# Performance work log

Hardware: AMD Instinct MI355X
Metric: run time of the kernel (lower is better)

The kernel has to match this reference:

```python
"""Bidirectional hybrid encoder trunk: DEPTH pre-RMSNorm residual layers, each a single parallel-branch mixer sub-layer.
Per layer: h = RMSNorm(x); one combined input projection h @ w_in is partitioned into
  A: dilated sliding-window attention (3 head groups with (window, dilation) = (128,1), (512,4), (2048,16), 8 heads x 128 each,
     64 strided keys per side + self, outputs of the groups combined per position/head by their softmax denominators)
  B: Hyena order-2 operator (3 width-3 centred-conv projections v, x1, x2; two implicit long filters per channel and direction,
     FFT convolution, forward + backward direction summed)
  C: differential attention (8 heads, two softmax maps per head, learned lambda, per-head RMSNorm), dense over all keys in 128-query blocks
  plus a SiLU gate path per branch and three per-channel sigmoid merge gates.
Each branch output * SiLU(gate path) is projected to D_MODEL, merged by its sigmoid gate, summed, then one output projection.
A T5 bucketed relative-position bias table (shared by all layers) is added to the logits of mixers A and C.
Input x: (BATCH, SEQ, D_MODEL) float32. Output: (BATCH, SEQ, D_MODEL).
"""
import math
import jax, jax.numpy as jnp
from jax import lax
import numpy as np

D_MODEL = 2048
BATCH = 1
SEQ = 8192
DEPTH = 4

BRANCH_WIDTH = 1024
N_BRANCH = 3
DIL_PAIRS = ((128, 1), (512, 4), (2048, 16))
N_DIL_GROUPS = 3
A_HEADS = 8
A_HEAD_DIM = 128
HY_BANDS = 16
HY_EMB_DIM = 1 + 2 * HY_BANDS
HY_FFN = 64
HY_ORDER = 2
HY_SHORT = 3
HY_TARGET = 1e-2
HY_FAST_PCT = 0.3
HY_SLOW_PCT = 1.5
C_HEADS = 8
C_QK_DIM = 64
C_V_DIM = 128
Q_BLOCK = 128
N_BUCKETS = 32
REL_MAX_DIST = 1024
N_BIAS_HEADS = N_DIL_GROUPS * A_HEADS + C_HEADS
NORM_EPS = 1e-6
NEG = -1e30

A_QKV_COLS = N_DIL_GROUPS * 3 * A_HEADS * A_HEAD_DIM
B_IN_COLS = (HY_ORDER + 1) * BRANCH_WIDTH
C_QKV_COLS = 2 * 2 * C_HEADS * C_QK_DIM + C_HEADS * C_V_DIM
MERGE_COLS = N_BRANCH * D_MODEL
COL_SIZES = (A_QKV_COLS, BRANCH_WIDTH, B_IN_COLS, BRANCH_WIDTH, C_QKV_COLS, BRANCH_WIDTH, MERGE_COLS)
IN_COLS = int(sum(COL_SIZES))
SPLITS = [int(s) for s in np.cumsum(COL_SIZES)[:-1]]


def rms_norm(x, g):
    xf = x.astype(jnp.float32)
    y = xf * lax.rsqrt(jnp.mean(xf * xf, axis=-1, keepdims=True) + NORM_EPS)
    return (y * g.astype(jnp.float32)).astype(x.dtype)


def t5_bucket(rel):
    """T5 bidirectional bucket of rel = key_pos - query_pos (int32)."""
    nb = N_BUCKETS // 2
    max_exact = nb // 2
    ret = (rel > 0).astype(jnp.int32) * nb
    n = jnp.abs(rel)
    nf = jnp.maximum(n, 1).astype(jnp.float32)
    large = max_exact + (jnp.log(nf / max_exact) / math.log(REL_MAX_DIST / max_exact) * (nb - max_exact)).astype(jnp.int32)
    large = jnp.minimum(large, nb - 1)
    return ret + jnp.where(n < max_exact, n, large)


def dilated_group(q, k, v, bias_tab, dil, reach):
    """q,k,v: (B,S,H,hd). Each query attends to positions i + dil*j, |j| <= reach.
    Keys are gathered by stride (residue classes mod dil), then banded blocks of size reach.
    Returns output (B,S,H,hd) and log-denominator (B,S,H)."""
    B, S, H, hd = q.shape
    n = S // dil
    blk = reach
    nb = -(-n // blk)
    n_pad = nb * blk

    def split_res(t):
        return t.reshape(B, n, dil, H, hd).transpose(0, 2, 3, 1, 4)

    qs, ks, vs = split_res(q), split_res(k), split_res(v)
    qb = jnp.pad(qs, ((0, 0), (0, 0), (0, 0), (0, n_pad - n), (0, 0))).reshape(B, dil, H, nb, blk, hd)

    def band(t):
        tp = jnp.pad(t, ((0, 0), (0, 0), (0, 0), (blk, n_pad - n + blk), (0, 0)))
        tb = tp.reshape(B, dil, H, nb + 2, blk, hd)
        return jnp.concatenate([tb[:, :, :, :-2], tb[:, :, :, 1:-1], tb[:, :, :, 2:]], axis=4)

    kb, vb = band(ks), band(vs)
    t_idx = jnp.arange(blk)[:, None]
    u_idx = jnp.arange(3 * blk)[None, :]
    rel = u_idx - blk - t_idx
    m_k = jnp.arange(nb)[:, None, None] * blk - blk + u_idx
    valid = (jnp.abs(rel) <= reach)[None] & (m_k >= 0) & (m_k < n)
    bias = bias_tab[t5_bucket(rel * dil)].astype(jnp.float32).transpose(2, 0, 1)
    scale = 1.0 / math.sqrt(hd)
    logits = jnp.einsum('bdhnqc,bdhnkc->bdhnqk', qb, kb, preferred_element_type=jnp.float32) * scale
    logits = jnp.where(valid[None, None, None], logits + bias[None, None, :, None], NEG)
    lse = jax.nn.logsumexp(logits, axis=-1)
    p = jnp.exp(logits - lse[..., None])
    o = jnp.einsum('bdhnqk,bdhnkc->bdhnqc', p.astype(v.dtype), vb)
    o = o.reshape(B, dil, H, n_pad, hd)[:, :, :, :n].transpose(0, 3, 1, 2, 4).reshape(B, S, H, hd)
    lse = lse.reshape(B, dil, H, n_pad)[..., :n].transpose(0, 3, 1, 2).reshape(B, S, H)
    return o, lse


def diff_attention(q, k, v, lam, bias_tab):
    """q,k: (B,S,H,2,dq); v: (B,S,H,dv); lam scalar; bias_tab (N_BUCKETS,H). Dense bidirectional, 128-query blocks."""
    B, S, H, _, dq = q.shape
    nqb = S // Q_BLOCK
    qb = q.reshape(B, nqb, Q_BLOCK, H, 2, dq).transpose(1, 0, 2, 3, 4, 5)
    kpos = jnp.arange(S)
    scale = 1.0 / math.sqrt(dq)

    def one_block(args):
        qblk, bi = args
        qpos = bi * Q_BLOCK + jnp.arange(Q_BLOCK)
        bias = bias_tab[t5_bucket(kpos[None, :] - qpos[:, None])].astype(jnp.float32).transpose(2, 0, 1)
        logits = jnp.einsum('bqhcd,bkhcd->bhcqk', qblk, k, preferred_element_type=jnp.float32) * scale
        p = jax.nn.softmax(logits + bias[None, :, None], axis=-1)
        a = p[:, :, 0] - lam * p[:, :, 1]
        return jnp.einsum('bhqk,bkhd->bqhd', a.astype(v.dtype), v)

    o = lax.map(one_block, (qb, jnp.arange(nqb)))
    return o.transpose(1, 0, 2, 3, 4).reshape(B, S, H, v.shape[-1])


def short_conv(u, w):
    """Centred depthwise conv of width HY_SHORT. u: (B,S,C), w: (HY_SHORT,C)."""
    C = u.shape[-1]
    pad = HY_SHORT // 2
    return lax.conv_general_dilated(u, w[:, None, :].astype(u.dtype), window_strides=(1,), padding=((pad, pad),),
                                    dimension_numbers=('NWC', 'WIO', 'NWC'), feature_group_count=C)


def hyena_filters(L, w1, b1, freq, w2, b2, w3):
    """Implicit filters for positions 0..L-1: (L, HY_ORDER, 2 directions, BRANCH_WIDTH) float32."""
    f32 = jnp.float32
    t = jnp.linspace(0.0, 1.0, L, dtype=f32)[:, None]
    w = 2.0 * math.pi * jnp.arange(L, dtype=f32)[:, None] / L
    fb = jnp.linspace(1e-4, HY_BANDS - 1, HY_BANDS, dtype=f32)[None]
    z = jnp.concatenate([t, jnp.cos(fb * w), -jnp.sin(fb * w)], axis=-1)
    freq = freq.astype(f32)
    hid = jnp.sin(freq[0] * (z @ w1.astype(f32) + b1.astype(f32)))
    hid = jnp.sin(freq[1] * (hid @ w2.astype(f32) + b2.astype(f32)))
    h = (hid @ w3.astype(f32)).reshape(L, HY_ORDER, 2, BRANCH_WIDTH)
    max_decay = math.log(HY_TARGET) / HY_FAST_PCT
    min_decay = math.log(HY_TARGET) / HY_SLOW_PCT
    deltas = jnp.linspace(min_decay, max_decay, BRANCH_WIDTH, dtype=f32)
    decay = jnp.exp(-t * jnp.abs(deltas)[None])
    return h * decay[:, None, None, :]


def fft_conv(z, h):
    """One-sided long convolution y[t] = sum_{s<=t} h[t-s] z[s]. z: (B,L,C) f32, h: (L,C) f32."""
    L = z.shape[1]
    n = 2 * L
    Z = jnp.fft.rfft(z, n=n, axis=1)
    Hf = jnp.fft.rfft(h, n=n, axis=0)
    return jnp.fft.irfft(Z * Hf[None], n=n, axis=1)[:, :L]


def bidir_long_conv(z, h_fwd, h_bwd, skip):
    zf = z.astype(jnp.float32)
    y = fft_conv(zf, h_fwd) + jnp.flip(fft_conv(jnp.flip(zf, 1), h_bwd), 1) + skip.astype(jnp.float32) * zf
    return y.astype(z.dtype)


def setup_inputs(seed: int = 0) -> dict:
    key = jax.random.key(seed)
    ks = jax.random.split(key, 20)
    f32 = jnp.float32
    nrm = lambda k, shape, s: jax.random.normal(k, shape, f32) * s
    return {
        "x": nrm(ks[0], (BATCH, SEQ, D_MODEL), 1.0),
        "norm_g": 1.0 + nrm(ks[1], (DEPTH, D_MODEL), 0.02),
        "final_g": 1.0 + nrm(ks[2], (D_MODEL,), 0.02),
        "w_in": nrm(ks[3], (DEPTH, D_MODEL, IN_COLS), D_MODEL ** -0.5),
        "merge_b": nrm(ks[4], (DEPTH, N_BRANCH, D_MODEL), 0.02),
        "rel_bias": nrm(ks[5], (N_BUCKETS, N_BIAS_HEADS), 0.2),
        "hy_conv": nrm(ks[6], (DEPTH, HY_SHORT, B_IN_COLS), HY_SHORT ** -0.5),
        "hy_w1": nrm(ks[7], (DEPTH, HY_EMB_DIM, HY_FFN), HY_EMB_DIM ** -0.5),
        "hy_b1": nrm(ks[8], (DEPTH, HY_FFN), 0.1),
        "hy_freq": 1.0 + nrm(ks[9], (DEPTH, 2, HY_FFN), 0.05),
        "hy_w2": nrm(ks[10], (DEPTH, HY_FFN, HY_FFN), HY_FFN ** -0.5),
        "hy_b2": nrm(ks[11], (DEPTH, HY_FFN), 0.1),
        "hy_w3": nrm(ks[12], (DEPTH, HY_FFN, HY_ORDER * 2 * BRANCH_WIDTH), 0.05 * HY_FFN ** -0.5),
        "hy_skip": nrm(ks[13], (DEPTH, HY_ORDER, BRANCH_WIDTH), 0.5),
        "diff_lam": nrm(ks[14], (DEPTH, 4, C_QK_DIM), 0.1),
        "diff_g": 1.0 + nrm(ks[15], (DEPTH, C_V_DIM), 0.02),
        "w_proj": nrm(ks[16], (DEPTH, N_BRANCH, BRANCH_WIDTH, D_MODEL), BRANCH_WIDTH ** -0.5),
        "w_out": nrm(ks[17], (DEPTH, D_MODEL, D_MODEL), D_MODEL ** -0.5),
    }


def reference(x, norm_g, final_g, w_in, merge_b, rel_bias, hy_conv, hy_w1, hy_b1, hy_freq, hy_w2, hy_b2, hy_w3,
              hy_skip, diff_lam, diff_g, w_proj, w_out):
    B, S, _ = x.shape
    W = BRANCH_WIDTH
    for l in range(DEPTH):
        h = rms_norm(x, norm_g[l])
        proj = h @ w_in[l]
        a_qkv, a_gate, b_in, b_gate, c_qkv, c_gate, merge = jnp.split(proj, SPLITS, axis=-1)

        a_qkv = a_qkv.reshape(B, S, N_DIL_GROUPS, 3, A_HEADS, A_HEAD_DIM)
        outs, lses = [], []
        for g, (win, dil) in enumerate(DIL_PAIRS):
            o_g, lse_g = dilated_group(a_qkv[:, :, g, 0], a_qkv[:, :, g, 1], a_qkv[:, :, g, 2],
                                       rel_bias[:, g * A_HEADS:(g + 1) * A_HEADS], dil, win // (2 * dil))
            outs.append(o_g)
            lses.append(lse_g)
        wts = jax.nn.softmax(jnp.stack(lses), axis=0)
        a_out = jnp.einsum('gbsh,gbshd->bshd', wts, jnp.stack(outs).astype(jnp.float32)).astype(x.dtype)
        a_out = a_out.reshape(B, S, W) * jax.nn.silu(a_gate)

        u = short_conv(b_in, hy_conv[l])
        v, x1, x2 = jnp.split(u, 3, axis=-1)
        filt = hyena_filters(S, hy_w1[l], hy_b1[l], hy_freq[l], hy_w2[l], hy_b2[l], hy_w3[l])
        z = v
        for o, gate in enumerate((x1, x2)):
            z = gate * bidir_long_conv(z, filt[:, o, 0], filt[:, o, 1], hy_skip[l, o])
        b_out = z * jax.nn.silu(b_gate)

        qk_w = 2 * C_HEADS * C_QK_DIM
        cq = c_qkv[..., :qk_w].reshape(B, S, C_HEADS, 2, C_QK_DIM)
        ck = c_qkv[..., qk_w:2 * qk_w].reshape(B, S, C_HEADS, 2, C_QK_DIM)
        cv = c_qkv[..., 2 * qk_w:].reshape(B, S, C_HEADS, C_V_DIM)
        lam_init = 0.8 - 0.6 * math.exp(-0.3 * l)
        dl = diff_lam[l].astype(jnp.float32)
        lam = jnp.exp(jnp.sum(dl[0] * dl[1])) - jnp.exp(jnp.sum(dl[2] * dl[3])) + lam_init
        c_o = diff_attention(cq, ck, cv, lam, rel_bias[:, N_DIL_GROUPS * A_HEADS:])
        c_o = rms_norm(c_o, diff_g[l]) * (1.0 - lam_init)
        c_out = c_o.reshape(B, S, W) * jax.nn.silu(c_gate)

        branches = jnp.stack([a_out, b_out, c_out], axis=2)
        proj_b = jnp.einsum('bsnw,nwd->bsnd', branches, w_proj[l])
        gates = jax.nn.sigmoid(merge.reshape(B, S, N_BRANCH, D_MODEL) + merge_b[l])
        y = jnp.sum(gates * proj_b, axis=2)
        x = x + y @ w_out[l]
    return rms_norm(x, final_g)
```

## Files before the change

kernel.hip:

```cpp
#include <hip/hip_runtime.h>
#include <hip/hip_cooperative_groups.h>
#include <cstdio>
namespace cg = cooperative_groups;
#define DI __device__ __forceinline__
#define LAS __attribute__((address_space(3)))
typedef unsigned short bf16_t;
typedef short bf16x8 __attribute__((ext_vector_type(8)));
typedef short s16x4 __attribute__((ext_vector_type(4)));
typedef float f32x4 __attribute__((ext_vector_type(4)));
typedef float f32x16 __attribute__((ext_vector_type(16)));
typedef float f32x2 __attribute__((ext_vector_type(2)));
typedef float cf __attribute__((ext_vector_type(2)));
typedef __bf16 bf16x2n __attribute__((ext_vector_type(2)));
typedef unsigned u32x2 __attribute__((ext_vector_type(2)));
typedef unsigned u32x4 __attribute__((ext_vector_type(4)));

DI unsigned pk2(float lo, float hi) { f32x2 v = {lo, hi}; return __builtin_bit_cast(unsigned, __builtin_convertvector(v, bf16x2n)); }
DI float bflo(unsigned u) { return __uint_as_float(u << 16); }
DI float bfhi(unsigned u) { return __uint_as_float(u & 0xffff0000u); }
DI float silu_f(float x) { return x * __builtin_amdgcn_rcpf(1.0f + __expf(-x)); }
DI float sigm_f(float x) { return __builtin_amdgcn_rcpf(1.0f + __expf(-x)); }

DI int tidx() { int t = threadIdx.x; asm volatile("" : "+v"(t)); return t; }

constexpr int S = 8192, D = 2048, NIN = 24576, DEPTH = 4;
constexpr int C_AGATE = 9216, C_BIN = 10240, C_BGATE = 13312, C_CQKV = 14336, C_CGATE = 17408, C_MERGE = 18432;
constexpr float LOG2E = 1.4426950408889634f;
constexpr int NTHR = 512, NWAVES = 8;
constexpr int LDS_MAIN = 143360, LDS_AUX = 16384, LDS_BYTES = LDS_MAIN + LDS_AUX;

constexpr size_t WS_WIN  = 0;
constexpr size_t WS_WPR  = WS_WIN  + (size_t)DEPTH * NIN * D * 2;
constexpr size_t WS_WOUT = WS_WPR  + (size_t)DEPTH * 3 * D * 1024 * 2;
constexpr size_t WS_SPEC = WS_WOUT + (size_t)DEPTH * D * D * 2;
constexpr size_t WS_HID2 = WS_SPEC + (size_t)DEPTH * 2 * 512 * 8208 * 16;
constexpr size_t WS_BIAS = WS_HID2 + (size_t)DEPTH * S * 64 * 4;
constexpr size_t WS_X    = WS_BIAS + 524288;
constexpr size_t WS_H    = WS_X    + (size_t)S * D * 4;
constexpr size_t WS_PROJ = WS_H    + (size_t)S * D * 2;
constexpr size_t WS_BINT = WS_PROJ + (size_t)S * NIN * 2;
constexpr size_t WS_VTA  = WS_BINT + (size_t)3072 * S * 4;
constexpr size_t WS_VTC  = WS_VTA  + (size_t)3 * 1024 * S * 2;
constexpr size_t WS_OA   = WS_VTC  + (size_t)1024 * S * 2;
constexpr size_t WS_LSEA = WS_OA   + (size_t)3 * S * 1024 * 4;
constexpr size_t WS_Z2T  = WS_LSEA + (size_t)3 * S * 8 * 4;
constexpr size_t WS_BR   = WS_Z2T  + (size_t)1024 * S * 4;
constexpr size_t WS_YF   = WS_BR   + (size_t)3 * S * 1024 * 2;
constexpr size_t WS_YB   = WS_YF   + (size_t)S * D * 4;
constexpr size_t WS_CTMP = WS_YB   + (size_t)S * D * 2;
constexpr size_t WS_BAR  = WS_CTMP + (size_t)S * 1024 * 4;
constexpr size_t WS_TT   = WS_BAR + 16384;
constexpr size_t WS_END  = WS_TT + (size_t)DEPTH * 4096 * S * 4;

struct Params {
    const float* in[18];
    float* out;
    unsigned char* ws;
    int ph_lo, ph_hi;
};
enum { I_X = 0, I_NORMG, I_FINALG, I_WIN, I_MERGEB, I_RELB, I_HYCONV, I_HYW1, I_HYB1, I_HYFREQ, I_HYW2, I_HYB2, I_HYW3, I_HYSKIP, I_DLAM, I_DG, I_WPROJ, I_WOUT };

namespace pg8 {
constexpr int BM = 256, BK = 64, HALF = 128, HTB = HALF * BK * 2, NXCD = 8, WGM = 8;
DI int lds_byte(int r, int c) { const int st = (r >> 4) * 2 + (c >> 5), rr = r & 15, cc = c & 31, ob = rr * 64 + cc * 2; return st * 1024 + (ob ^ (((ob >> 9) & 1) << 5)); }
DI void stage_rc(int b, int& R, int& C) { const int st = b / 1024, sb = b % 1024, swz = sb ^ (((sb >> 9) & 1) << 5); R = (st >> 1) * 16 + swz / 64; C = (st & 1) * 32 + (swz % 64) / 2; }
DI int perm32(int rho) { const int n = rho >> 4, i = rho & 15; return 8 * (i >> 2) + 4 * n + (i & 3); }
struct Unit { int pm, pn; };
struct Gemm { const bf16_t* A; const bf16_t* Bt; int M, N, K; };
struct StaticOrder {
    int nM, nN, nwg, G, c;
    DI void init(int M, int N, int G_, int c_) { nM = M / BM; nN = N / BM; nwg = nM * nN; G = G_; c = c_; }
    DI bool next(int i, Unit& u) const {
        const long L = (long)i * G + c; if (L >= nwg) return false;
        int wgid = (int)L; { const int q = nwg / NXCD, r = nwg % NXCD, xcd = wgid % NXCD, off = wgid / NXCD; wgid = (xcd < r ? xcd * (q + 1) : r * (q + 1) + (xcd - r) * q) + off; }
        const int nig = WGM * nN, gid = wgid / nig, fm = gid * WGM, gsz = (nM - fm) < WGM ? (nM - fm) : WGM;
        u.pm = fm + ((wgid % nig) % gsz); u.pn = (wgid % nig) / gsz; return true;
    }
};
template <class Epi, class Sched>
DI void gemm_phase(LAS unsigned char* lds, const Gemm g, const Sched& S, const Epi& E) {
    const int tid = tidx(), wid = __builtin_amdgcn_readfirstlane(tid >> 6), lane = tid & 63, wr = wid >> 2, wc = wid & 3, fr = lane & 15, fq = lane >> 4;
    const int K = g.K, nt = K / BK;
    unsigned voffA[2], voffB[2];
#pragma unroll
    for (int i = 0; i < 2; ++i) { int R, C; stage_rc(tid * 16 + i * 8192, R, C); const int Rb = Epi::PERM ? ((R & ~31) + perm32(R & 31)) : R; voffA[i] = (unsigned)(R * K + C) * 2u; voffB[i] = (unsigned)(Rb * K + C) * 2u; }
    const size_t kstep = (size_t)(BK * 2);
    const size_t hstep = (size_t)HALF * K * 2;
    const size_t tstep = 2 * hstep;
    const unsigned ldsw = (unsigned)wid * 1024u;
    const int aoff = lds_byte(wr * 64 + fr, fq * 8), boff = lds_byte(wc * 32 + fr, fq * 8);
#define PG8_SA(b, h) (((b) * 2 + (h)) * HTB)
#define PG8_SB(b, h) ((4 + (b) * 2 + (h)) * HTB)
#define PG8_STAGE(bufoff, gbase, voff) do { _Pragma("unroll") for (int _i = 0; _i < 2; ++_i) \
        __builtin_amdgcn_global_load_lds((const unsigned*)((const char*)(gbase) + (voff)[_i]), (LAS unsigned*)(lds + (bufoff) + ldsw + _i * 8192), 16, 0, 0); } while (0)
#define PG8_LDA(dst, b, h) do { _Pragma("unroll") for (int m = 0; m < 4; ++m) _Pragma("unroll") for (int k = 0; k < 2; ++k) dst[m][k] = *(const LAS bf16x8*)(lds + PG8_SA(b, h) + aoff + m * 2048 + k * 1024); } while (0)
#define PG8_LDB(dst, b, h) do { _Pragma("unroll") for (int n = 0; n < 2; ++n) _Pragma("unroll") for (int k = 0; k < 2; ++k) dst[n][k] = *(const LAS bf16x8*)(lds + PG8_SB(b, h) + boff + n * 2048 + k * 1024); } while (0)
#define PG8_MMA(ai, bj, At, Bt) do { __builtin_amdgcn_s_setprio(1); _Pragma("unroll") for (int m = 0; m < 4; ++m) _Pragma("unroll") for (int n = 0; n < 2; ++n) _Pragma("unroll") for (int k = 0; k < 2; ++k) \
        acc[ai][bj][m][n] = __builtin_amdgcn_mfma_f32_16x16x32_bf16(Bt[n][k], At[m][k], acc[ai][bj][m][n], 0, 0, 0); __builtin_amdgcn_s_setprio(0); } while (0)
#define PG8_WAIT_V(n) asm volatile("s_waitcnt vmcnt(" #n ")" ::: "memory")
#define PG8_WAIT_L(n) asm volatile("s_waitcnt lgkmcnt(" #n ")" ::: "memory")
#define PG8_BAR __builtin_amdgcn_s_barrier()
#define PG8_SCHED __builtin_amdgcn_sched_barrier(0)
    Unit cur, nxt; int ui = 0;
    if (!S.next(0, cur)) return;
    f32x4 acc[2][2][4][2];
#pragma unroll
    for (int a = 0; a < 2; ++a)
#pragma unroll
        for (int b = 0; b < 2; ++b)
#pragma unroll
            for (int m = 0; m < 4; ++m)
#pragma unroll
                for (int n = 0; n < 2; ++n) acc[a][b][m][n] = (f32x4){0.f, 0.f, 0.f, 0.f};
    bf16x8 At[4][2], B0[2][2], B1[2][2];
    const char* cA = (const char*)g.A + (size_t)cur.pm * tstep; const char* cB = (const char*)g.Bt + (size_t)cur.pn * tstep;
    PG8_STAGE(PG8_SB(0, 0), cB, voffB); PG8_STAGE(PG8_SA(0, 0), cA, voffA); PG8_STAGE(PG8_SB(0, 1), cB + hstep, voffB); PG8_STAGE(PG8_SA(0, 1), cA + hstep, voffA);
    if (wr == 1) PG8_BAR;
    PG8_WAIT_V(4); PG8_BAR;
    PG8_STAGE(PG8_SB(1, 0), cB + kstep, voffB); PG8_STAGE(PG8_SA(1, 0), cA + kstep, voffA); PG8_STAGE(PG8_SB(1, 1), cB + hstep + kstep, voffB);
    PG8_WAIT_V(6); PG8_BAR;
    for (;;) {
        const bool has_next = S.next(ui + 1, nxt);
        const char* nA = has_next ? (const char*)g.A + (size_t)nxt.pm * tstep : cA; const char* nB = has_next ? (const char*)g.Bt + (size_t)nxt.pn * tstep : cB;
        for (int t = 0; t < nt; t += 2) {
            const bool last = (t == nt - 2);
            const char* a1 = cA + (size_t)(t + 1) * kstep;
            const char* a2 = last ? nA : cA + (size_t)(t + 2) * kstep; const char* b2 = last ? nB : cB + (size_t)(t + 2) * kstep;
            const char* a3 = a2 + kstep; const char* b3 = b2 + kstep;
            PG8_LDB(B0, 0, 0); PG8_SCHED; PG8_LDA(At, 0, 0); PG8_STAGE(PG8_SA(1, 1), a1 + hstep, voffA);
            PG8_WAIT_L(8); PG8_BAR; PG8_WAIT_L(0); PG8_MMA(0, 0, At, B0); PG8_BAR; PG8_SCHED;
            PG8_LDB(B1, 0, 1); PG8_STAGE(PG8_SB(0, 0), b2, voffB);
            PG8_BAR; PG8_WAIT_L(0); PG8_MMA(0, 1, At, B1); PG8_BAR;
            PG8_LDA(At, 0, 1); PG8_STAGE(PG8_SA(0, 0), a2, voffA);
            PG8_BAR; PG8_WAIT_L(0); PG8_MMA(1, 0, At, B0); PG8_BAR; PG8_SCHED;
            PG8_STAGE(PG8_SB(0, 1), b2 + hstep, voffB);
            PG8_WAIT_V(6); PG8_BAR; PG8_MMA(1, 1, At, B1); PG8_BAR;
            PG8_LDB(B0, 1, 0); PG8_SCHED; PG8_LDA(At, 1, 0); PG8_STAGE(PG8_SA(0, 1), a2 + hstep, voffA);
            PG8_WAIT_L(8); PG8_BAR; PG8_WAIT_L(0); PG8_MMA(0, 0, At, B0); PG8_BAR; PG8_SCHED;
            PG8_LDB(B1, 1, 1); PG8_STAGE(PG8_SB(1, 0), b3, voffB);
            PG8_BAR; PG8_WAIT_L(0); PG8_MMA(0, 1, At, B1); PG8_BAR;
            PG8_LDA(At, 1, 1); PG8_STAGE(PG8_SA(1, 0), a3, voffA);
            PG8_BAR; PG8_WAIT_L(0); PG8_MMA(1, 0, At, B0); PG8_BAR; PG8_SCHED;
            PG8_STAGE(PG8_SB(1, 1), b3 + hstep, voffB);
            PG8_WAIT_V(6); PG8_BAR; PG8_MMA(1, 1, At, B1); PG8_BAR;
        }
        E(acc, cur, wr, wc, fr, fq);
        if (!has_next) break;
#pragma unroll
        for (int a = 0; a < 2; ++a)
#pragma unroll
            for (int b = 0; b < 2; ++b)
#pragma unroll
                for (int m = 0; m < 4; ++m)
#pragma unroll
                    for (int n = 0; n < 2; ++n) acc[a][b][m][n] = (f32x4){0.f, 0.f, 0.f, 0.f};
        cur = nxt; cA = nA; cB = nB; ++ui;
    }
    PG8_WAIT_V(0);
    if (wr == 0) PG8_BAR;
    PG8_BAR;
#undef PG8_SA
#undef PG8_SB
#undef PG8_STAGE
#undef PG8_LDA
#undef PG8_LDB
#undef PG8_MMA
#undef PG8_WAIT_V
#undef PG8_WAIT_L
#undef PG8_BAR
#undef PG8_SCHED
}
}

struct EpiIn {
    static constexpr bool PERM = true;
    bf16_t* proj; bf16_t* vta; bf16_t* vtc; float* bint; LAS unsigned char* tlds;
    DI void operator()(const f32x4 (&acc)[2][2][4][2], const pg8::Unit& u, int wr, int wc, int fr, int fq) const {
        const int colt = u.pn * 256;
        int kind = 0;
        if (colt < C_AGATE) { if ((colt % 3072) >= 2048) kind = 1; }
        else if (colt >= C_BIN && colt < C_BGATE) kind = 2;
        else if (colt >= C_CQKV + 2048 && colt < C_CGATE) kind = 3;
        const int row0 = u.pm * 256 + wr * 64 + fr, col0 = colt + wc * 32 + 8 * fq;
        if (kind == 0) {
#pragma unroll
            for (int ai = 0; ai < 2; ++ai)
#pragma unroll
                for (int m = 0; m < 4; ++m) { bf16_t* rp = proj + (size_t)(row0 + ai * 128 + m * 16) * NIN + col0;
#pragma unroll
                    for (int bj = 0; bj < 2; ++bj) { const f32x4 a = acc[ai][bj][m][0], b = acc[ai][bj][m][1];
                        u32x4 o = {pk2(a[0], a[1]), pk2(a[2], a[3]), pk2(b[0], b[1]), pk2(b[2], b[3])}; *(u32x4*)(rp + bj * 128) = o; } }
        } else if (kind == 1 && colt >= 2 * 3072) {
            bf16_t* base = vta + (ptrdiff_t)(2 * 1024 - 2 * 3072 - 2048) * (ptrdiff_t)S;
#pragma unroll
            for (int ai = 0; ai < 2; ++ai) { const int prow = fr * (S >> 4) + ((u.pm * 256 + ai * 128 + wr * 64) >> 4);
#pragma unroll
                for (int bj = 0; bj < 2; ++bj)
#pragma unroll
                    for (int n = 0; n < 2; ++n)
#pragma unroll
                        for (int e = 0; e < 4; ++e) { u32x2 o = {pk2(acc[ai][bj][0][n][e], acc[ai][bj][1][n][e]), pk2(acc[ai][bj][2][n][e], acc[ai][bj][3][n][e])};
                            *(u32x2*)(base + (ptrdiff_t)(col0 + bj * 128 + n * 4 + e) * (ptrdiff_t)S + prow) = o; } }
        } else {
            const int lane = fr + 16 * fq, wave = wr * 4 + wc;
            LAS float* tl = (LAS float*)(tlds + wave * 2304);
            const int cl = lane >> 1, hs = lane & 1;
            const int colg = colt + wc * 32 + cl;
#pragma unroll
            for (int ai = 0; ai < 2; ++ai)
#pragma unroll
                for (int bj = 0; bj < 2; ++bj)
#pragma unroll
                    for (int m = 0; m < 4; ++m) {
                        const int rowb = u.pm * 256 + ai * 128 + wr * 64 + m * 16;
#pragma unroll
                        for (int n = 0; n < 2; ++n)
#pragma unroll
                            for (int e = 0; e < 4; ++e) tl[(8 * fq + 4 * n + e) * 17 + fr] = acc[ai][bj][m][n][e];
                        __builtin_amdgcn_wave_barrier();
                        const LAS float* tc = tl + cl * 17;
                        const int col = colg + bj * 128;
                        if (kind == 2) {
                            f32x4 o0 = {tc[8 * hs], tc[8 * hs + 1], tc[8 * hs + 2], tc[8 * hs + 3]}, o1 = {tc[8 * hs + 4], tc[8 * hs + 5], tc[8 * hs + 6], tc[8 * hs + 7]};
                            float* bp = bint + (size_t)(col - C_BIN) * S + rowb + 8 * hs;
                            *(f32x4*)bp = o0; *(f32x4*)(bp + 4) = o1;
                        } else if (kind == 3) {
                            u32x4 o = {pk2(tc[4 * hs], tc[4 * hs + 1]), pk2(tc[4 * hs + 2], tc[4 * hs + 3]), pk2(tc[8 + 4 * hs], tc[9 + 4 * hs]), pk2(tc[10 + 4 * hs], tc[11 + 4 * hs])};
                            *(u32x4*)(vtc + (size_t)(col - (C_CQKV + 2048)) * S + rowb + 8 * hs) = o;
                        } else if (colt < 3072) {
                            u32x4 o = {pk2(tc[8 * hs], tc[8 * hs + 1]), pk2(tc[8 * hs + 2], tc[8 * hs + 3]), pk2(tc[8 * hs + 4], tc[8 * hs + 5]), pk2(tc[8 * hs + 6], tc[8 * hs + 7])};
                            *(u32x4*)(vta + (size_t)(col - 2048) * S + rowb + 8 * hs) = o;
                        } else {
#pragma unroll
                            for (int k = 0; k < 2; ++k) { const int res = 2 * hs + k;
                                u32x2 o = {pk2(tc[res], tc[res + 4]), pk2(tc[res + 8], tc[res + 12])};
                                *(u32x2*)(vta + (size_t)(1024 + col - 3072 - 2048) * S + res * (S >> 2) + (rowb >> 2)) = o; }
                        }
                        __builtin_amdgcn_wave_barrier();
                    }
        }
    }
};
struct ProjOrder {
    pg8::StaticOrder so;
    DI bool next(int i, pg8::Unit& u) const { pg8::Unit b; if (!so.next(i / 3, b)) return false; const int nb = i % 3; u.pm = b.pm + 32 * nb; u.pn = b.pn + 8 * nb; return true; }
};
struct EpiProj {   static constexpr bool PERM = false;
    const bf16_t* proj; const float* mb; float* yf; bf16_t* yb;
    DI void operator()(const f32x4 (&acc)[2][2][4][2], const pg8::Unit& u, int wr, int wc, int fr, int fq) const {
        const int nb = u.pm >> 5;
        const int row0 = (u.pm & 31) * 256 + wr * 64 + fr, col0 = (u.pn & 7) * 256 + wc * 32 + 4 * fq;
        f32x4 b4[2][2];
#pragma unroll
        for (int bj = 0; bj < 2; ++bj)
#pragma unroll
            for (int n = 0; n < 2; ++n) b4[bj][n] = *(const f32x4*)(mb + nb * D + col0 + bj * 128 + n * 16);
#pragma unroll
        for (int ai = 0; ai < 2; ++ai)
#pragma unroll
            for (int mp = 0; mp < 2; ++mp) {
                u32x2 mg[2][2][2]; f32x4 yv[2][2][2];
#pragma unroll
                for (int mi = 0; mi < 2; ++mi) { const int row = row0 + ai * 128 + (2 * mp + mi) * 16;
#pragma unroll
                    for (int bj = 0; bj < 2; ++bj)
#pragma unroll
                        for (int n = 0; n < 2; ++n) { const int col = col0 + bj * 128 + n * 16;
                            mg[mi][bj][n] = *(const u32x2*)(proj + (size_t)row * NIN + C_MERGE + nb * D + col);
                            if (nb > 0) yv[mi][bj][n] = *(const f32x4*)(yf + (size_t)row * D + col); else yv[mi][bj][n] = (f32x4){0.f, 0.f, 0.f, 0.f}; } }
#pragma unroll
                for (int mi = 0; mi < 2; ++mi) { const int m = 2 * mp + mi; const int row = row0 + ai * 128 + m * 16;
#pragma unroll
                    for (int bj = 0; bj < 2; ++bj)
#pragma unroll
                        for (int n = 0; n < 2; ++n) { const int col = col0 + bj * 128 + n * 16; const f32x4 a = acc[ai][bj][m][n]; const u32x2 g2 = mg[mi][bj][n]; const f32x4 bb = b4[bj][n];
                            f32x4 v = yv[mi][bj][n];
                            v[0] += a[0] * sigm_f(bflo(g2[0]) + bb[0]); v[1] += a[1] * sigm_f(bfhi(g2[0]) + bb[1]);
                            v[2] += a[2] * sigm_f(bflo(g2[1]) + bb[2]); v[3] += a[3] * sigm_f(bfhi(g2[1]) + bb[3]);
                            if (nb < 2) *(f32x4*)(yf + (size_t)row * D + col) = v;
                            else { u32x2 o = {pk2(v[0], v[1]), pk2(v[2], v[3])}; *(u32x2*)(yb + (size_t)row * D + col) = o; } } }
            }
    }
};
struct EpiOut {   static constexpr bool PERM = false;
    const float* xold; float* xnew;
    DI void operator()(const f32x4 (&acc)[2][2][4][2], const pg8::Unit& u, int wr, int wc, int fr, int fq) const {
        const int row0 = u.pm * 256 + wr * 64 + fr, col0 = u.pn * 256 + wc * 32 + 4 * fq;
#pragma unroll
        for (int ai = 0; ai < 2; ++ai)
#pragma unroll
            for (int mp = 0; mp < 2; ++mp) {
                f32x4 xv[2][2][2];
#pragma unroll
                for (int mi = 0; mi < 2; ++mi)
#pragma unroll
                    for (int bj = 0; bj < 2; ++bj)
#pragma unroll
                        for (int n = 0; n < 2; ++n) xv[mi][bj][n] = *(const f32x4*)(xold + (size_t)(row0 + ai * 128 + (2 * mp + mi) * 16) * D + col0 + bj * 128 + n * 16);
#pragma unroll
                for (int mi = 0; mi < 2; ++mi)
#pragma unroll
                    for (int bj = 0; bj < 2; ++bj)
#pragma unroll
                        for (int n = 0; n < 2; ++n) *(f32x4*)(xnew + (size_t)(row0 + ai * 128 + (2 * mp + mi) * 16) * D + col0 + bj * 128 + n * 16) = xv[mi][bj][n] + acc[ai][bj][2 * mp + mi][n];
            }
    }
};
DI float wave_sum(float v) {
#pragma unroll
    for (int o = 1; o < 64; o <<= 1) v += __shfl_xor(v, o);
    return v;
}
DI int crow(int reg, int h) { return (reg & 3) + 8 * (reg >> 2) + 4 * h; }
DI bf16x8 pack8(const f32x16& x, const int s) {
    u32x4 p;
    p[0] = pk2(x[8 * s + 0], x[8 * s + 1]); p[1] = pk2(x[8 * s + 2], x[8 * s + 3]);
    p[2] = pk2(x[8 * s + 4], x[8 * s + 5]); p[3] = pk2(x[8 * s + 6], x[8 * s + 7]);
    return __builtin_bit_cast(bf16x8, p);
}
#define MFMA32(a, b, c) __builtin_amdgcn_mfma_f32_32x32x16_bf16((a), (b), (c), 0, 0, 0)

DI void transpose_item(const float* Wsrc, int K, int N, bf16_t* WT, LAS float* scr, int item, int lane) {
    const int nblk = N / 64, kb = item / nblk, nb = item % nblk, k0 = 64 * kb, n0 = 64 * nb;
    const int lr = lane >> 4, lc = (lane & 15) * 4;
    f32x4 v[16];
#pragma unroll
    for (int i = 0; i < 16; ++i) v[i] = *(const f32x4*)(Wsrc + (size_t)(k0 + 4 * i + lr) * N + n0 + lc);
#pragma unroll
    for (int i = 0; i < 16; ++i) { LAS float* d = scr + (4 * i + lr) * 65 + lc; d[0] = v[i][0]; d[1] = v[i][1]; d[2] = v[i][2]; d[3] = v[i][3]; }
    __builtin_amdgcn_wave_barrier();
    const int c = lane & 7;
#pragma unroll
    for (int j = 0; j < 8; ++j) { const int n = (lane >> 3) + 8 * j; const LAS float* s = scr + (8 * c) * 65 + n;
        u32x4 o; o[0] = pk2(s[0 * 65], s[1 * 65]); o[1] = pk2(s[2 * 65], s[3 * 65]); o[2] = pk2(s[4 * 65], s[5 * 65]); o[3] = pk2(s[6 * 65], s[7 * 65]);
        *(u32x4*)(WT + (size_t)(n0 + n) * K + k0 + 8 * c) = o; }
    __builtin_amdgcn_wave_barrier();
}
DI int t5_bucket(int rel) {
    const int ret = rel > 0 ? 16 : 0; const int n = rel < 0 ? -rel : rel;
    const float nf = (float)(n > 1 ? n : 1);
    int large = 8 + (int)(logf(nf / 8.0f) / 4.852030263919617f * 8.0f);
    large = large < 15 ? large : 15;
    return ret + (n < 8 ? n : large);
}
DI void phase_prologue(const Params& p, LAS unsigned char* lds) {
    const int tid = tidx(), wave = tid >> 6, lane = tid & 63;
    const int gw = blockIdx.x * NWAVES + wave, NGW = gridDim.x * NWAVES;
    LAS float* scr = (LAS float*)(lds + wave * 16640);
    bf16_t* win_t = (bf16_t*)(p.ws + WS_WIN); bf16_t* wpr_t = (bf16_t*)(p.ws + WS_WPR); bf16_t* wout_t = (bf16_t*)(p.ws + WS_WOUT);
    constexpr int IT_IN = (D / 64) * (NIN / 64), IT_PR = (1024 / 64) * (D / 64), IT_OUT = (D / 64) * (D / 64);
    constexpr int TOT = DEPTH * IT_IN + DEPTH * 3 * IT_PR + DEPTH * IT_OUT;
    for (int it = gw; it < TOT; it += NGW) {
        int r = it;
        if (r < DEPTH * IT_IN) { const int l = r / IT_IN; transpose_item(p.in[I_WIN] + (size_t)l * D * NIN, D, NIN, win_t + (size_t)l * NIN * D, scr, r % IT_IN, lane); continue; }
        r -= DEPTH * IT_IN;
        if (r < DEPTH * 3 * IT_PR) { const int l = r / IT_PR; transpose_item(p.in[I_WPROJ] + (size_t)l * 1024 * D, 1024, D, wpr_t + (size_t)l * D * 1024, scr, r % IT_PR, lane); continue; }
        r -= DEPTH * 3 * IT_PR;
        { const int l = r / IT_OUT; transpose_item(p.in[I_WOUT] + (size_t)l * D * D, D, D, wout_t + (size_t)l * D * D, scr, r % IT_OUT, lane); }
    }
    float* bias = (float*)(p.ws + WS_BIAS);
    for (int i = blockIdx.x * NTHR + tid; i < 32 * 2049; i += gridDim.x * NTHR) {
        const int hd = i / 2049, rel = (i % 2049) - 1024;
        bias[i] = p.in[I_RELB][t5_bucket(rel) * 32 + hd] * LOG2E;
    }
    __syncthreads();
    LAS float* zemb = (LAS float*)lds;
    LAS float* h1 = (LAS float*)(lds + 2048);
    float* hid2 = (float*)(p.ws + WS_HID2);
    for (int rb = blockIdx.x; rb < S / 8; rb += gridDim.x) {
        const int rl = tid >> 6, j = tid & 63, i = rb * 8 + rl;
        if (j < 33) {
            float z;
            if (j == 0) z = (float)i / 8191.0f;
            else { const int k = (j - 1) & 15; const float fb = 1e-4f + (float)k * ((15.0f - 1e-4f) / 15.0f); const float w = 6.283185307179586f * (float)i / 8192.0f; const float a = fb * w; z = (j <= 16) ? cosf(a) : -sinf(a); }
            zemb[rl * 36 + j] = z;
        }
        __syncthreads();
        for (int l = 0; l < DEPTH; ++l) {
            float a1 = p.in[I_HYB1][l * 64 + j];
            for (int e = 0; e < 33; ++e) a1 += zemb[rl * 36 + e] * p.in[I_HYW1][(l * 33 + e) * 64 + j];
            h1[rl * 64 + j] = sinf(p.in[I_HYFREQ][(l * 2 + 0) * 64 + j] * a1);
            __syncthreads();
            float a2 = p.in[I_HYB2][l * 64 + j];
            for (int e = 0; e < 64; ++e) a2 += h1[rl * 64 + e] * p.in[I_HYW2][(l * 64 + e) * 64 + j];
            hid2[((size_t)l * S + i) * 64 + j] = sinf(p.in[I_HYFREQ][(l * 2 + 1) * 64 + j] * a2);
            __syncthreads();
        }
    }
}


DI void split8(const f32x4 a, const f32x4 b, bf16x8& hi, bf16x8& lo) {
    u32x4 h, l2;
    h[0] = pk2(a[0], a[1]); h[1] = pk2(a[2], a[3]); h[2] = pk2(b[0], b[1]); h[3] = pk2(b[2], b[3]);
    l2[0] = pk2(a[0] - bflo(h[0]), a[1] - bfhi(h[0])); l2[1] = pk2(a[2] - bflo(h[1]), a[3] - bfhi(h[1]));
    l2[2] = pk2(b[0] - bflo(h[2]), b[1] - bfhi(h[2])); l2[3] = pk2(b[2] - bflo(h[3]), b[3] - bfhi(h[3]));
    hi = __builtin_bit_cast(bf16x8, h); lo = __builtin_bit_cast(bf16x8, l2);
}
DI void phase_tgen(const Params& p) {
    const int tid = tidx(), wave = tid >> 6, lane = tid & 63, r = lane & 31, hh = lane >> 5;
    float* tt = (float*)(p.ws + WS_TT);
    for (int it = blockIdx.x * NWAVES + wave; it < DEPTH * 128 * 4; it += gridDim.x * NWAVES) {
        const int l = it >> 9, cb = (it >> 2) & 127, rc = it & 3;
        const float* w3 = p.in[I_HYW3] + (size_t)l * 64 * 4096 + cb * 32 + r;
        bf16x8 ahi[4], alo[4];
#pragma unroll
        for (int ks = 0; ks < 4; ++ks) {
            f32x4 a, b;
#pragma unroll
            for (int j = 0; j < 4; ++j) { a[j] = w3[(size_t)(16 * ks + 8 * hh + j) * 4096]; b[j] = w3[(size_t)(16 * ks + 8 * hh + 4 + j) * 4096]; }
            split8(a, b, ahi[ks], alo[ks]);
        }
        const float* hid2 = (const float*)(p.ws + WS_HID2) + (size_t)l * S * 64;
        f32x4 ha[4], hb[4];
        { const float* hr = hid2 + (size_t)(rc * 2048 + r) * 64 + 8 * hh;
#pragma unroll
          for (int ks = 0; ks < 4; ++ks) { ha[ks] = *(const f32x4*)(hr + 16 * ks); hb[ks] = *(const f32x4*)(hr + 16 * ks + 4); } }
#pragma unroll 1
        for (int rb = 0; rb < 64; ++rb) {
            const int i0 = rc * 2048 + rb * 32;
            bf16x8 bhi[4], blo[4];
#pragma unroll
            for (int ks = 0; ks < 4; ++ks) split8(ha[ks], hb[ks], bhi[ks], blo[ks]);
            if (rb + 1 < 64) { const float* hr = hid2 + (size_t)(i0 + 32 + r) * 64 + 8 * hh;
#pragma unroll
                for (int ks = 0; ks < 4; ++ks) { ha[ks] = *(const f32x4*)(hr + 16 * ks); hb[ks] = *(const f32x4*)(hr + 16 * ks + 4); } }
            f32x16 acc;
#pragma unroll
            for (int i = 0; i < 16; ++i) acc[i] = 0.f;
#pragma unroll
            for (int ks = 0; ks < 4; ++ks) { acc = MFMA32(ahi[ks], bhi[ks], acc); acc = MFMA32(ahi[ks], blo[ks], acc); acc = MFMA32(alo[ks], bhi[ks], acc); }
            float* tp = tt + ((size_t)l * 4096 + cb * 32) * S + i0 + r;
#pragma unroll
            for (int reg = 0; reg < 16; ++reg) tp[(size_t)crow(reg, hh) * S] = acc[reg];
        }
    }
}

#define XI(i) ((i) + ((i) >> 4) + ((i) >> 8))
DI cf cmul(cf a, cf b) {
    cf t, r;
    asm("v_pk_mul_f32 %0, %1, %2 op_sel:[0,0] op_sel_hi:[0,1]" : "=v"(t) : "v"(a), "v"(b));
    asm("v_pk_fma_f32 %0, %1, %2, %3 op_sel:[1,1,0] op_sel_hi:[1,0,1] neg_lo:[0,1,0]" : "=v"(r) : "v"(a), "v"(b), "v"(t));
    return r;
}
DI cf twid(float frac) { float c = __builtin_amdgcn_cosf(frac), s = __builtin_amdgcn_sinf(frac); asm volatile("s_nop 1" : "+v"(c), "+v"(s)); return (cf){c, -s}; }
DI cf twidc(float frac) { float c = __builtin_amdgcn_cosf(frac), s = __builtin_amdgcn_sinf(frac); asm volatile("s_nop 1" : "+v"(c), "+v"(s)); return (cf){c, s}; }
DI void fwd4(cf& a0, cf& a1, cf& a2, cf& a3) {
    const cf s02 = a0 + a2, d02 = a0 - a2, s13 = a1 + a3, d13 = a1 - a3;
    a0 = s02 + s13; a2 = s02 - s13;
    a1 = (cf){d02.x + d13.y, d02.y - d13.x};
    a3 = (cf){d02.x - d13.y, d02.y + d13.x};
}
DI void inv4(cf& b0, cf& b1, cf& b2, cf& b3) {
    const cf s02 = b0 + b2, d02 = b0 - b2, s13 = b1 + b3, d13 = b1 - b3;
    b0 = s02 + s13; b2 = s02 - s13;
    b1 = (cf){d02.x - d13.y, d02.y + d13.x};
    b3 = (cf){d02.x + d13.y, d02.y - d13.x};
}
template <int LOGM> DI void fwd_r4_pass(LAS cf* X, int tid) {
    asm volatile("" : "+v"(tid));
    constexpr int M = 1 << LOGM, q = M >> 2;
#pragma unroll 2
    for (int t = tid; t < 4096; t += NTHR) {
        const int j = t & (q - 1), base = (t >> (LOGM - 2)) * M + j;
        constexpr int QP = (q >= 256) ? (q + (q >> 4) + (q >> 8)) : ((q == 16) ? 17 : 1);
        LAS cf* xp = X + XI(base);
        cf a0 = xp[0], a1 = xp[QP], a2 = xp[2 * QP], a3 = xp[3 * QP];
        fwd4(a0, a1, a2, a3);
        const cf w1 = twid((float)j * (1.0f / M)), w2 = cmul(w1, w1), w3 = cmul(w2, w1);
        xp[0] = a0; xp[QP] = cmul(a1, w1); xp[2 * QP] = cmul(a2, w2); xp[3 * QP] = cmul(a3, w3);
    }
}
template <int LOGM> DI void inv_r4_pass(LAS cf* X, int tid) {
    asm volatile("" : "+v"(tid));
    constexpr int M = 1 << LOGM, q = M >> 2;
#pragma unroll 2
    for (int t = tid; t < 4096; t += NTHR) {
        const int j = t & (q - 1), base = (t >> (LOGM - 2)) * M + j;
        const cf w1 = twidc((float)j * (1.0f / M)), w2 = cmul(w1, w1), w3 = cmul(w2, w1);
        constexpr int QP = (q >= 256) ? (q + (q >> 4) + (q >> 8)) : ((q == 16) ? 17 : 1);
        LAS cf* xp = X + XI(base);
        cf b0 = xp[0], b1 = cmul(xp[QP], w1), b2 = cmul(xp[2 * QP], w2), b3 = cmul(xp[3 * QP], w3);
        inv4(b0, b1, b2, b3);
        xp[0] = b0; xp[QP] = b1; xp[2 * QP] = b2; xp[3 * QP] = b3;
    }
}
template <int LOGM> DI void fwd16(cf (&v)[16], int j) {
    constexpr int M = 1 << LOGM, q = M >> 4;
#pragma unroll
    for (int n = 0; n < 4; ++n) {
        fwd4(v[n], v[n + 4], v[n + 8], v[n + 12]);
        const cf w1 = twid((float)(j + n * q) * (1.0f / M)), w2 = cmul(w1, w1), w3 = cmul(w2, w1);
        v[n + 4] = cmul(v[n + 4], w1); v[n + 8] = cmul(v[n + 8], w2); v[n + 12] = cmul(v[n + 12], w3);
    }
    const cf u1 = twid((float)j * (4.0f / M)), u2 = cmul(u1, u1), u3 = cmul(u2, u1);
#pragma unroll
    for (int m = 0; m < 4; ++m) {
        fwd4(v[4 * m], v[4 * m + 1], v[4 * m + 2], v[4 * m + 3]);
        v[4 * m + 1] = cmul(v[4 * m + 1], u1); v[4 * m + 2] = cmul(v[4 * m + 2], u2); v[4 * m + 3] = cmul(v[4 * m + 3], u3);
    }
}
template <int LOGM> DI void inv16(cf (&v)[16], int j) {
    constexpr int M = 1 << LOGM, q = M >> 4;
    const cf u1 = twidc((float)j * (4.0f / M)), u2 = cmul(u1, u1), u3 = cmul(u2, u1);
#pragma unroll
    for (int m = 0; m < 4; ++m) {
        v[4 * m + 1] = cmul(v[4 * m + 1], u1); v[4 * m + 2] = cmul(v[4 * m + 2], u2); v[4 * m + 3] = cmul(v[4 * m + 3], u3);
        inv4(v[4 * m], v[4 * m + 1], v[4 * m + 2], v[4 * m + 3]);
    }
#pragma unroll
    for (int n = 0; n < 4; ++n) {
        const cf w1 = twidc((float)(j + n * q) * (1.0f / M)), w2 = cmul(w1, w1), w3 = cmul(w2, w1);
        v[n + 4] = cmul(v[n + 4], w1); v[n + 8] = cmul(v[n + 8], w2); v[n + 12] = cmul(v[n + 12], w3);
        inv4(v[n], v[n + 4], v[n + 8], v[n + 12]);
    }
}
template <int LOGM> DI void fwd_r16_pass(LAS cf* X, int tid) {
    asm volatile("" : "+v"(tid));
    constexpr int M = 1 << LOGM, q = M >> 4;
#pragma unroll 1
    for (int t = tid; t < 1024; t += NTHR) {
        const int j = t & (q - 1), base = (t >> (LOGM - 4)) * M + j;
        constexpr int QP = (q >= 256) ? (q + (q >> 4) + (q >> 8)) : ((q == 16) ? 17 : 1);
        LAS cf* xp = X + XI(base);
        cf v[16];
#pragma unroll
        for (int n = 0; n < 16; ++n) v[n] = xp[n * QP];
        fwd16<LOGM>(v, j);
#pragma unroll
        for (int n = 0; n < 16; ++n) xp[n * QP] = v[n];
    }
}
template <int LOGM> DI void inv_r16_pass(LAS cf* X, int tid) {
    asm volatile("" : "+v"(tid));
    constexpr int M = 1 << LOGM, q = M >> 4;
#pragma unroll 1
    for (int t = tid; t < 1024; t += NTHR) {
        const int j = t & (q - 1), base = (t >> (LOGM - 4)) * M + j;
        constexpr int QP = (q >= 256) ? (q + (q >> 4) + (q >> 8)) : ((q == 16) ? 17 : 1);
        LAS cf* xp = X + XI(base);
        cf v[16];
#pragma unroll
        for (int n = 0; n < 16; ++n) v[n] = xp[n * QP];
        inv16<LOGM>(v, j);
#pragma unroll
        for (int n = 0; n < 16; ++n) xp[n * QP] = v[n];
    }
}
DI int rev4(int pp) { const unsigned br = __brev((unsigned)pp) >> 18; return (int)(((br & 0x2AAAu) >> 1) | ((br & 0x1555u) << 1)); }
DI void fft_forward(LAS cf* X, int tid) {
    fwd_r4_pass<14>(X, tid); __syncthreads();
    fwd_r16_pass<12>(X, tid); __syncthreads();
    fwd_r16_pass<8>(X, tid); __syncthreads();
    fwd_r16_pass<4>(X, tid); __syncthreads();
}
constexpr int SPEC_STRIDE = 8208;
DI void fft_conv(LAS cf* X, const f32x4* spec, int tid) {
    fft_forward(X, tid);
#pragma unroll 8
    for (int r = 0; r < 16; ++r) {
        const int k = tid + NTHR * r; const int pp = rev4(k);
        const f32x4 sp = spec[k]; const cf P = (cf){sp[0], sp[1]}, Mq = (cf){sp[2], sp[3]};
        const cf z = X[XI(pp)];
        if (k == 0) { X[XI(pp)] = cmul(z, P) + cmul((cf){z.x, -z.y}, Mq); }
        else { const int pm = rev4(16384 - k); const cf zm = X[XI(pm)];
            const cf y = cmul(z, P) + cmul((cf){zm.x, -zm.y}, Mq);
            const cf t = cmul((cf){zm.x, -zm.y}, P) + cmul(z, Mq);
            X[XI(pp)] = y; X[XI(pm)] = (cf){t.x, -t.y}; }
    }
    if (tid == 0) { const int pp = rev4(8192); const f32x4 sp = spec[8192]; const cf z = X[XI(pp)]; X[XI(pp)] = cmul(z, (cf){sp[0], sp[1]}) + cmul((cf){z.x, -z.y}, (cf){sp[2], sp[3]}); }
    __syncthreads();
    inv_r16_pass<4>(X, tid); __syncthreads();
    inv_r16_pass<8>(X, tid); __syncthreads();
    inv_r16_pass<12>(X, tid); __syncthreads();
    inv_r4_pass<14>(X, tid); __syncthreads();
}


typedef _Float16 hc __attribute__((ext_vector_type(2)));
DI hc hcmul(hc a, hc b) { hc t, r;
    asm("v_pk_mul_f16 %0, %1, %2 op_sel:[0,0] op_sel_hi:[0,1]" : "=v"(t) : "v"(a), "v"(b));
    asm("v_pk_fma_f16 %0, %1, %2, %3 op_sel:[1,1,0] op_sel_hi:[1,0,1] neg_lo:[0,1,0]" : "=v"(r) : "v"(a), "v"(b), "v"(t)); return r; }
DI hc hadd_mi(hc a, hc b) { hc r; asm("v_pk_add_f16 %0, %1, %2 op_sel:[0,1] op_sel_hi:[1,0] neg_hi:[0,1]" : "=v"(r) : "v"(a), "v"(b)); return r; }
DI hc hadd_pi(hc a, hc b) { hc r; asm("v_pk_add_f16 %0, %1, %2 op_sel:[0,1] op_sel_hi:[1,0] neg_lo:[0,1]" : "=v"(r) : "v"(a), "v"(b)); return r; }
DI hc htwid(float frac) { float c = __builtin_amdgcn_cosf(frac), s = __builtin_amdgcn_sinf(frac); asm volatile("s_nop 1" : "+v"(c), "+v"(s)); return (hc){(_Float16)c, (_Float16)(-s)}; }
DI hc htwidc(float frac) { float c = __builtin_amdgcn_cosf(frac), s = __builtin_amdgcn_sinf(frac); asm volatile("s_nop 1" : "+v"(c), "+v"(s)); return (hc){(_Float16)c, (_Float16)s}; }
DI void hfwd4(hc& a0, hc& a1, hc& a2, hc& a3) {
    const hc s02 = a0 + a2, d02 = a0 - a2, s13 = a1 + a3, d13 = a1 - a3;
    a0 = s02 + s13; a2 = s02 - s13; a1 = hadd_mi(d02, d13); a3 = hadd_pi(d02, d13);
}
DI void hinv4(hc& b0, hc& b1, hc& b2, hc& b3) {
    const hc s02 = b0 + b2, d02 = b0 - b2, s13 = b1 + b3, d13 = b1 - b3;
    b0 = s02 + s13; b2 = s02 - s13; b1 = hadd_pi(d02, d13); b3 = hadd_mi(d02, d13);
}
template <int LOGM> DI void hfwd_r4_pass(LAS hc* X, int tid) {
    asm volatile("" : "+v"(tid));
    constexpr int M = 1 << LOGM, q = M >> 2;
#pragma unroll 8
    for (int t = tid; t < 4096; t += NTHR) {
        const int j = t & (q - 1), base = (t >> (LOGM - 2)) * M + j;
        constexpr int QP = (q >= 256) ? (q + (q >> 4) + (q >> 8)) : ((q == 16) ? 17 : 1);
        LAS hc* xp = X + XI(base);
        hc a0 = xp[0], a1 = xp[QP], a2 = xp[2 * QP], a3 = xp[3 * QP];
        hfwd4(a0, a1, a2, a3);
        const hc w1 = htwid((float)j * (1.0f / M)), w2 = hcmul(w1, w1), w3 = hcmul(w2, w1);
        xp[0] = a0; xp[QP] = hcmul(a1, w1); xp[2 * QP] = hcmul(a2, w2); xp[3 * QP] = hcmul(a3, w3);
    }
}
template <int LOGM> DI void hinv_r4_pass(LAS hc* X, int tid) {
    asm volatile("" : "+v"(tid));
    constexpr int M = 1 << LOGM, q = M >> 2;
#pragma unroll 8
    for (int t = tid; t < 4096; t += NTHR) {
        const int j = t & (q - 1), base = (t >> (LOGM - 2)) * M + j;
        const hc w1 = htwidc((float)j * (1.0f / M)), w2 = hcmul(w1, w1), w3 = hcmul(w2, w1);
        constexpr int QP = (q >= 256) ? (q + (q >> 4) + (q >> 8)) : ((q == 16) ? 17 : 1);
        LAS hc* xp = X + XI(base);
        hc b0 = xp[0], b1 = hcmul(xp[QP], w1), b2 = hcmul(xp[2 * QP], w2), b3 = hcmul(xp[3 * QP], w3);
        hinv4(b0, b1, b2, b3);
        xp[0] = b0; xp[QP] = b1; xp[2 * QP] = b2; xp[3 * QP] = b3;
    }
}
template <int LOGM> DI void hfwd16(hc (&v)[16], int j) {
    constexpr int M = 1 << LOGM, q = M >> 4;
#pragma unroll
    for (int n = 0; n < 4; ++n) {
        hfwd4(v[n], v[n + 4], v[n + 8], v[n + 12]);
        const hc w1 = htwid((float)(j + n * q) * (1.0f / M)), w2 = hcmul(w1, w1), w3 = hcmul(w2, w1);
        v[n + 4] = hcmul(v[n + 4], w1); v[n + 8] = hcmul(v[n + 8], w2); v[n + 12] = hcmul(v[n + 12], w3);
    }
    const hc u1 = htwid((float)j * (4.0f / M)), u2 = hcmul(u1, u1), u3 = hcmul(u2, u1);
#pragma unroll
    for (int m = 0; m < 4; ++m) {
        hfwd4(v[4 * m], v[4 * m + 1], v[4 * m + 2], v[4 * m + 3]);
        v[4 * m + 1] = hcmul(v[4 * m + 1], u1); v[4 * m + 2] = hcmul(v[4 * m + 2], u2); v[4 * m + 3] = hcmul(v[4 * m + 3], u3);
    }
}
template <int LOGM> DI void hinv16(hc (&v)[16], int j) {
    constexpr int M = 1 << LOGM, q = M >> 4;
    const hc u1 = htwidc((float)j * (4.0f / M)), u2 = hcmul(u1, u1), u3 = hcmul(u2, u1);
#pragma unroll
    for (int m = 0; m < 4; ++m) {
        v[4 * m + 1] = hcmul(v[4 * m + 1], u1); v[4 * m + 2] = hcmul(v[4 * m + 2], u2); v[4 * m + 3] = hcmul(v[4 * m + 3], u3);
        hinv4(v[4 * m], v[4 * m + 1], v[4 * m + 2], v[4 * m + 3]);
    }
#pragma unroll
    for (int n = 0; n < 4; ++n) {
        const hc w1 = htwidc((float)(j + n * q) * (1.0f / M)), w2 = hcmul(w1, w1), w3 = hcmul(w2, w1);
        v[n + 4] = hcmul(v[n + 4], w1); v[n + 8] = hcmul(v[n + 8], w2); v[n + 12] = hcmul(v[n + 12], w3);
        hinv4(v[n], v[n + 4], v[n + 8], v[n + 12]);
    }
}
template <int LOGM, bool FWD> DI void h_r16_pass(LAS hc* X, int tid) {
    asm volatile("" : "+v"(tid));
    constexpr int M = 1 << LOGM, q = M >> 4;
#pragma unroll
    for (int t = tid; t < 1024; t += NTHR) {
        const int j = t & (q - 1), base = (t >> (LOGM - 4)) * M + j;
        constexpr int QP = (q >= 256) ? (q + (q >> 4) + (q >> 8)) : ((q == 16) ? 17 : 1);
        LAS hc* xp = X + XI(base);
        hc v[16];
#pragma unroll
        for (int n = 0; n < 16; ++n) v[n] = xp[n * QP];
        if (FWD) hfwd16<LOGM>(v, j); else hinv16<LOGM>(v, j);
#pragma unroll
        for (int n = 0; n < 16; ++n) xp[n * QP] = v[n];
    }
}
DI void fft_conv_h(LAS hc* X, const f32x4* spec, int tid) {
    hfwd_r4_pass<14>(X, tid); __syncthreads();
    h_r16_pass<12, true>(X, tid); __syncthreads();
    h_r16_pass<8, true>(X, tid); __syncthreads();
    h_r16_pass<4, true>(X, tid); __syncthreads();
#pragma unroll 8
    for (int r = 0; r < 16; ++r) {
        const int k = tid + NTHR * r; const int pp = rev4(k);
        const f32x4 sp = spec[k]; const cf P = (cf){sp[0], sp[1]} * 256.0f, Mq = (cf){sp[2], sp[3]} * 256.0f;
        const hc zh = X[XI(pp)]; const cf z = (cf){(float)zh.x, (float)zh.y};
        if (k == 0) { const cf y = cmul(z, P) + cmul((cf){z.x, -z.y}, Mq); X[XI(pp)] = (hc){(_Float16)y.x, (_Float16)y.y}; }
        else { const int pm = rev4(16384 - k); const hc zmh = X[XI(pm)]; const cf zm = (cf){(float)zmh.x, (float)zmh.y};
            const cf y = cmul(z, P) + cmul((cf){zm.x, -zm.y}, Mq);
            const cf t = cmul((cf){zm.x, -zm.y}, P) + cmul(z, Mq);
            X[XI(pp)] = (hc){(_Float16)y.x, (_Float16)y.y}; X[XI(pm)] = (hc){(_Float16)t.x, (_Float16)(-t.y)}; }
    }
    if (tid == 0) { const int pp = rev4(8192); const f32x4 sp = spec[8192]; const hc zh = X[XI(pp)]; const cf z = (cf){(float)zh.x, (float)zh.y};
        const cf y = (cmul(z, (cf){sp[0], sp[1]}) + cmul((cf){z.x, -z.y}, (cf){sp[2], sp[3]})) * 256.0f; X[XI(pp)] = (hc){(_Float16)y.x, (_Float16)y.y}; }
    __syncthreads();
    h_r16_pass<4, false>(X, tid); __syncthreads();
    h_r16_pass<8, false>(X, tid); __syncthreads();
    h_r16_pass<12, false>(X, tid); __syncthreads();
    hinv_r4_pass<14>(X, tid); __syncthreads();
}

DI void spectra_item(const Params& p, int item, LAS unsigned char* lds) {
    int tid = tidx(); asm volatile("" : "+v"(tid));
    const int l = item >> 10, o = (item >> 9) & 1, pr = item & 511, a = 2 * pr;
    LAS hc* X = (LAS hc*)lds; LAS float* aux = (LAS float*)(lds + LDS_MAIN);
    const float mind = -3.0701134573253943f, maxd = -15.350567286626972f;
    const float da = fabsf(mind + (float)a * ((maxd - mind) / 1023.0f)), db = fabsf(mind + (float)(a + 1) * ((maxd - mind) / 1023.0f));
    const float ska = p.in[I_HYSKIP][(l * 2 + o) * 1024 + a], skb = p.in[I_HYSKIP][(l * 2 + o) * 1024 + a + 1];
    const float* tf = (const float*)(p.ws + WS_TT) + ((size_t)l * 4096 + (o * 2 + 0) * 1024 + a) * S;
    const float* tb = (const float*)(p.ws + WS_TT) + ((size_t)l * 4096 + (o * 2 + 1) * 1024 + a) * S;
#pragma unroll 16
    for (int rr = 0; rr < 16; ++rr) {
        const int i = tid + NTHR * rr;
        const float ti = (float)i / 8191.0f; const float ea = __expf(-ti * da), eb = __expf(-ti * db);
        const float fa = tf[i] * ea, fb = tf[S + i] * eb, ba = tb[i] * ea, bb = tb[S + i] * eb;
        if (i == 0) { X[XI(0)] = (hc){(_Float16)((fa + ba + ska) * 256.0f), (_Float16)((fb + bb + skb) * 256.0f)}; X[XI(8192)] = (hc){(_Float16)0.f, (_Float16)0.f}; }
        else { X[XI(i)] = (hc){(_Float16)(fa * 256.0f), (_Float16)(fb * 256.0f)}; X[XI(16384 - i)] = (hc){(_Float16)(ba * 256.0f), (_Float16)(bb * 256.0f)}; }
    }
    __syncthreads();
    hfwd_r4_pass<14>(X, tid); __syncthreads();
    h_r16_pass<12, true>(X, tid); __syncthreads();
    h_r16_pass<8, true>(X, tid); __syncthreads();
    h_r16_pass<4, true>(X, tid); __syncthreads();
    f32x4* spec = (f32x4*)(p.ws + WS_SPEC) + (size_t)item * SPEC_STRIDE;
    const float sc = 0.5f / 16384.0f / 256.0f;
    for (int r = 0; r < 17; ++r) {
        const int k = tid + NTHR * r; if (k > 8192) break;
        const hc Fh = X[XI(rev4(k))], Fmh = X[XI(rev4((16384 - k) & 16383))]; const cf F = (cf){(float)Fh.x, (float)Fh.y}, Fm = (cf){(float)Fmh.x, (float)Fmh.y};
        const cf Fc = (cf){Fm.x, -Fm.y};
        const cf Ha = (F + Fc) * 0.5f, tt = (F - Fc) * 0.5f; const cf Hb = (cf){tt.y, -tt.x};
        const cf P = (Ha + Hb) * sc, Mq = (Ha - Hb) * sc;
        spec[k] = (f32x4){P.x, P.y, Mq.x, Mq.y};
    }
    __syncthreads();
}

DI float conv3(const float* row, int t, float w0, float w1, float w2) {
    const float c = row[t]; float pv = row[t > 0 ? t - 1 : 0], nx = row[t < S - 1 ? t + 1 : S - 1];
    pv = t > 0 ? pv : 0.f; nx = t < S - 1 ? nx : 0.f;
    return w0 * pv + w1 * c + w2 * nx;
}
DI void hyena_item(const Params& p, int l, int pr, LAS unsigned char* lds) {
    int tid = tidx(); asm volatile("" : "+v"(tid)); const int a = 2 * pr;
    LAS hc* X = (LAS hc*)lds;
    const float* bint = (const float*)(p.ws + WS_BINT);
    const float* cw = p.in[I_HYCONV] + (size_t)l * 3 * 3072;
    float w[3][2][3];
#pragma unroll
    for (int wh = 0; wh < 3; ++wh)
#pragma unroll
        for (int c = 0; c < 2; ++c)
#pragma unroll
            for (int k = 0; k < 3; ++k) w[wh][c][k] = cw[k * 3072 + wh * 1024 + a + c];
    const f32x4* spec = (const f32x4*)(p.ws + WS_SPEC);
    const hc hzero = (hc){(_Float16)0.f, (_Float16)0.f};
#pragma unroll 8
    for (int r = 0; r < 16; ++r) { const int t = tid + NTHR * r;
        const float va = conv3(bint + (size_t)a * S, t, w[0][0][0], w[0][0][1], w[0][0][2]), vb = conv3(bint + (size_t)(a + 1) * S, t, w[0][1][0], w[0][1][1], w[0][1][2]);
        X[XI(t)] = (hc){(_Float16)(va * 0.25f), (_Float16)(vb * 0.25f)};
        X[XI(t + 8192)] = hzero; }
    __syncthreads();
    fft_conv_h(X, spec + (size_t)((l * 2 + 0) * 512 + pr) * SPEC_STRIDE, tid);
#pragma unroll 8
    for (int r = 0; r < 16; ++r) { const int t = tid + NTHR * r; const hc y = X[XI(t)];
        const float za = (float)y.x * (1.0f / 64.0f) * conv3(bint + (size_t)(1024 + a) * S, t, w[1][0][0], w[1][0][1], w[1][0][2]);
        const float zb = (float)y.y * (1.0f / 64.0f) * conv3(bint + (size_t)(1024 + a + 1) * S, t, w[1][1][0], w[1][1][1], w[1][1][2]);
        X[XI(t)] = (hc){(_Float16)(za * 0.25f), (_Float16)(zb * 0.25f)};
        X[XI(t + 8192)] = hzero; }
    __syncthreads();
    fft_conv_h(X, spec + (size_t)((l * 2 + 1) * 512 + pr) * SPEC_STRIDE, tid);
    float* z2t = (float*)(p.ws + WS_Z2T);
#pragma unroll 8
    for (int r = 0; r < 16; ++r) { const int t = tid + NTHR * r; const hc y = X[XI(t)];
        z2t[(size_t)a * S + t] = (float)y.x * (1.0f / 64.0f) * conv3(bint + (size_t)(2048 + a) * S, t, w[2][0][0], w[2][0][1], w[2][0][2]);
        z2t[(size_t)(a + 1) * S + t] = (float)y.y * (1.0f / 64.0f) * conv3(bint + (size_t)(2048 + a + 1) * S, t, w[2][1][0], w[2][1][1], w[2][1][2]); }
    __syncthreads();
}
DI void phase_rmsnorm(const float* x, const float* g, bf16_t* hout, float* fout) {
    const int tid = tidx(), wave = tid >> 6, lane = tid & 63;
    for (int row = blockIdx.x * NWAVES + wave; row < S; row += gridDim.x * NWAVES) {
        const f32x4* xr = (const f32x4*)(x + (size_t)row * D) + lane;
        f32x4 v[8]; float s = 0.f;
#pragma unroll
        for (int j = 0; j < 8; ++j) { v[j] = xr[64 * j]; s += (v[j][0] * v[j][0] + v[j][1] * v[j][1]) + (v[j][2] * v[j][2] + v[j][3] * v[j][3]); }
        const float rstd = rsqrtf(wave_sum(s) * (1.0f / D) + 1e-6f);
#pragma unroll
        for (int j = 0; j < 8; ++j) { const f32x4 gg = ((const f32x4*)g)[lane + 64 * j]; const f32x4 y = v[j] * rstd * gg;
            if (hout) { u32x2 o = {pk2(y[0], y[1]), pk2(y[2], y[3])}; ((u32x2*)(hout + (size_t)row * D))[lane + 64 * j] = o; }
            else ((f32x4*)(fout + (size_t)row * D))[lane + 64 * j] = y; }
    }
}

constexpr int KROW = 144, KBUF = 64 * KROW, VBUF = 128 * KROW;
DI void qk_half(const LAS unsigned char* kb_, const bf16x8 (&qf)[4], int r, int hh, f32x16& s) {
#pragma unroll
    for (int i = 0; i < 16; ++i) s[i] = 0.f;
#pragma unroll
    for (int ks = 0; ks < 4; ++ks) { const bf16x8 a = *(const LAS bf16x8*)(kb_ + r * KROW + 32 * ks + 16 * hh); s = MFMA32(a, qf[ks], s); }
}
DI void softmax_pv_half(f32x16& s, const LAS unsigned char* vb_, const LAS float* btab, int k0, int q0w, int r, int hh, float cs, float& m, float& lsum, f32x16 (&O)[4]) {
    const int q = q0w + r;
    const int relmin = k0 - q0w - 31, relmax = k0 + 31 - q0w;
    const bool far = (relmin >= 1024 || relmax <= -1024);
    float bc = 0.f, csx = cs;
    if (far) { bc = btab[relmin >= 1024 ? 2048 : 0]; }
    else {
        if (relmin >= -1024 && relmax <= 1024) {
            const LAS float* bp = btab + (k0 - q + 1024 + 4 * hh);
#pragma unroll
            for (int i = 0; i < 16; ++i) s[i] = s[i] * cs + bp[(i & 3) + 8 * (i >> 2)];
        } else {
#pragma unroll
            for (int i = 0; i < 16; ++i) { const int rel = k0 + crow(i, hh) - q; const int i0 = min(max(rel, -1024), 1024) + 1024; s[i] = s[i] * cs + btab[i0]; }
        }
        csx = 1.0f;
    }
    float mx = s[0];
#pragma unroll
    for (int i = 1; i < 16; ++i) mx = fmaxf(mx, s[i]);
    mx = mx * csx + bc;
    mx = fmaxf(mx, __shfl_xor(mx, 32));
    if (__any(mx > m + 8.0f)) {
        const float mnew = fmaxf(m, mx), alpha = __builtin_amdgcn_exp2f(m - mnew);
        m = mnew; lsum *= alpha;
#pragma unroll
        for (int db = 0; db < 4; ++db) O[db] *= alpha;
    }
    const float c2 = bc - m;
    float rs0 = 0.f, rs1 = 0.f;
#pragma unroll
    for (int i = 0; i < 16; i += 2) { s[i] = __builtin_amdgcn_exp2f(s[i] * csx + c2); s[i + 1] = __builtin_amdgcn_exp2f(s[i + 1] * csx + c2); rs0 += s[i]; rs1 += s[i + 1]; }
    lsum += rs0 + rs1;
#pragma unroll
    for (int ss = 0; ss < 2; ++ss) {
        const bf16x8 pf = pack8(s, ss);
#pragma unroll
        for (int db = 0; db < 4; ++db) {
            const bf16x8 vf = *(const LAS bf16x8*)(vb_ + (32 * db + r) * KROW + (16 * ss + 8 * hh) * 2);
            O[db] = MFMA32(vf, pf, O[db]);
        }
    }
}
DI void diff_flash(const bf16_t* proj, const bf16_t* vtc, int h, int c, int q0w, LAS unsigned char* lds, const LAS float* btab, f32x16 (&O)[4]) {
    int tid = tidx(); asm volatile("" : "+v"(tid)); const int lane = tid & 63, r = lane & 31, hh = lane >> 5;
    constexpr int NT = S / 64;
    bf16x8 qf[4];
    { const bf16_t* qp = proj + (size_t)(q0w + r) * NIN + C_CQKV + h * 128 + c * 64 + 8 * hh;
#pragma unroll
      for (int ks = 0; ks < 4; ++ks) qf[ks] = *(const bf16x8*)(qp + 16 * ks); }
#pragma unroll
    for (int db = 0; db < 4; ++db)
#pragma unroll
        for (int i = 0; i < 16; ++i) O[db][i] = 0.f;
    float m = -1e30f, lsum = 0.f;
    const float cs = 0.125f * LOG2E;
    const bf16_t* kg = proj + C_CQKV + 1024 + h * 128 + c * 64 + (size_t)(tid >> 3) * NIN + (tid & 7) * 8;
    const bf16_t* vg = vtc + (size_t)(h * 128 + (tid >> 3)) * S + (tid & 7) * 8;
    const int kst = (tid >> 3) * KROW + (tid & 7) * 16;
    LAS unsigned char* Kb = lds; LAS unsigned char* Vb = lds + 3 * KBUF;
    u32x4 kr = *(const u32x4*)kg, v0 = *(const u32x4*)vg, v1 = *(const u32x4*)(vg + (size_t)64 * S);
    __syncthreads();
    *(LAS u32x4*)(Kb + kst) = kr; *(LAS u32x4*)(Vb + kst) = v0; *(LAS u32x4*)(Vb + 64 * KROW + kst) = v1;
    kr = *(const u32x4*)(kg + (size_t)64 * NIN);
    *(LAS u32x4*)(Kb + KBUF + kst) = kr;
    __syncthreads();
    f32x16 sA, sB;
    qk_half(Kb, qf, r, hh, sA);
    int kc = 0, kn = KBUF, kw = 2 * KBUF;
#pragma unroll 1
    for (int t = 0; t < NT; ++t) {
        if (t + 2 < NT) kr = *(const u32x4*)(kg + (size_t)(t + 2) * 64 * NIN);
        if (t + 1 < NT) { v0 = *(const u32x4*)(vg + (t + 1) * 64); v1 = *(const u32x4*)(vg + (size_t)64 * S + (t + 1) * 64); }
        const LAS unsigned char* vb_ = Vb + (t & 1) * VBUF;
        qk_half(Kb + kc + 32 * KROW, qf, r, hh, sB);
        softmax_pv_half(sA, vb_, btab, t * 64, q0w, r, hh, cs, m, lsum, O);
        if (t + 1 < NT) qk_half(Kb + kn, qf, r, hh, sA);
        softmax_pv_half(sB, vb_ + 64, btab, t * 64 + 32, q0w, r, hh, cs, m, lsum, O);
        if (t + 2 < NT) *(LAS u32x4*)(Kb + kw + kst) = kr;
        if (t + 1 < NT) { LAS unsigned char* vn = Vb + ((t + 1) & 1) * VBUF; *(LAS u32x4*)(vn + kst) = v0; *(LAS u32x4*)(vn + 64 * KROW + kst) = v1; }
        __syncthreads();
        const int tmp = kc; kc = kn; kn = kw; kw = tmp;
    }
    const float lt = lsum + __shfl_xor(lsum, 32), inv = 1.0f / lt;
#pragma unroll
    for (int db = 0; db < 4; ++db) O[db] *= inv;
}
DI void softmax_half(f32x16& s, const LAS float* btab, int k0, int q0w, int r, int hh, float cs, float& m, float& lsum, f32x16 (&O)[4]) {
    const int q = q0w + r;
    const int relmin = k0 - q0w - 31, relmax = k0 + 31 - q0w;
    float bc = 0.f, csx = cs;
    if (relmin >= 1024 || relmax <= -1024) { bc = btab[relmin >= 1024 ? 2048 : 0]; }
    else {
        if (relmin >= -1024 && relmax <= 1024) {
            const LAS float* bp = btab + (k0 - q + 1024 + 4 * hh);
#pragma unroll
            for (int i = 0; i < 16; ++i) s[i] = s[i] * cs + bp[(i & 3) + 8 * (i >> 2)];
        } else {
#pragma unroll
            for (int i = 0; i < 16; ++i) { const int rel = k0 + crow(i, hh) - q; const int i0 = min(max(rel, -1024), 1024) + 1024; s[i] = s[i] * cs + btab[i0]; }
        }
        csx = 1.0f;
    }
    float mx = s[0];
#pragma unroll
    for (int i = 1; i < 16; ++i) mx = fmaxf(mx, s[i]);
    mx = mx * csx + bc;
    mx = fmaxf(mx, __shfl_xor(mx, 32));
    if (__any(mx > m + 8.0f)) {
        const float mnew = fmaxf(m, mx), alpha = __builtin_amdgcn_exp2f(m - mnew);
        m = mnew; lsum *= alpha;
#pragma unroll
        for (int db = 0; db < 4; ++db) O[db] *= alpha;
    }
    const float c2 = bc - m;
    float rs0 = 0.f, rs1 = 0.f;
#pragma unroll
    for (int i = 0; i < 16; i += 2) { s[i] = __builtin_amdgcn_exp2f(s[i] * csx + c2); s[i + 1] = __builtin_amdgcn_exp2f(s[i + 1] * csx + c2); rs0 += s[i]; rs1 += s[i + 1]; }
    lsum += rs0 + rs1;
}
constexpr int K3BUF = 64 * 128, V3BUF = 128 * 128;
DI void dstage_k(const bf16_t* kgl, LAS unsigned char* dst, int wave, int lane) {
    const int row = 8 * wave + (lane >> 3), gseg = (lane & 7) ^ ((row >> 1) & 7);
    __builtin_amdgcn_global_load_lds((const unsigned*)(kgl + (size_t)row * NIN + gseg * 8), (LAS unsigned*)(dst + wave * 1024), 16, 0, 0);
}
DI void dstage_v(const bf16_t* vgl, LAS unsigned char* dst, int wave, int lane) {
#pragma unroll
    for (int k = 0; k < 2; ++k) { const int ii = 2 * wave + k, row = 8 * ii + (lane >> 3), gseg = (lane & 7) ^ ((row >> 1) & 7);
        __builtin_amdgcn_global_load_lds((const unsigned*)(vgl + (size_t)row * S + gseg * 8), (LAS unsigned*)(dst + ii * 1024), 16, 0, 0); }
}
DI void diff_flash2(const bf16_t* proj, const bf16_t* vtc, int h, int c, int q0w, LAS unsigned char* lds, const LAS float* btab, f32x16 (&O)[4]) {
    int tid = tidx(); asm volatile("" : "+v"(tid)); const int lane = tid & 63, r = lane & 31, hh = lane >> 5, wave = __builtin_amdgcn_readfirstlane(tid >> 6);
    constexpr int NT = S / 64;
    bf16x8 qf[4];
    { const bf16_t* qp = proj + (size_t)(q0w + r) * NIN + C_CQKV + h * 128 + c * 64 + 8 * hh;
#pragma unroll
      for (int ks = 0; ks < 4; ++ks) qf[ks] = *(const bf16x8*)(qp + 16 * ks); }
#pragma unroll
    for (int db = 0; db < 4; ++db)
#pragma unroll
        for (int i = 0; i < 16; ++i) O[db][i] = 0.f;
    float m = -1e30f, lsum = 0.f;
    const float cs = 0.125f * LOG2E;
    const bf16_t* kg = proj + C_CQKV + 1024 + h * 128 + c * 64;
    const bf16_t* vg = vtc + (size_t)(h * 128) * S;
    LAS unsigned char* Kb = lds; LAS unsigned char* Vb = lds + 3 * K3BUF;
    __syncthreads();
    dstage_k(kg, Kb, wave, lane); dstage_v(vg, Vb, wave, lane); dstage_k(kg + (size_t)64 * NIN, Kb + K3BUF, wave, lane);
    asm volatile("s_waitcnt vmcnt(0)" ::: "memory");
    __syncthreads();
    const int swz = (r >> 1) & 7, rowoff = r * 128;
    int kso[4], vso[2];
#pragma unroll
    for (int ks = 0; ks < 4; ++ks) kso[ks] = rowoff + (((2 * ks + hh) ^ swz) << 4);
    bf16x8 kf[4], vf[8];
#pragma unroll
    for (int ks = 0; ks < 4; ++ks) kf[ks] = *(const LAS bf16x8*)(Kb + kso[ks]);
    int kc = 0, kn = K3BUF, kw = 2 * K3BUF;
#pragma unroll 1
    for (int t = 0; t < NT; ++t) {
        if (t + 2 < NT) dstage_k(kg + (size_t)(t + 2) * 64 * NIN, Kb + kw, wave, lane);
        if (t + 1 < NT) dstage_v(vg + (t + 1) * 64, Vb + ((t + 1) & 1) * V3BUF, wave, lane);
        const LAS unsigned char* vb_ = Vb + (t & 1) * V3BUF;
#pragma unroll
        for (int half = 0; half < 2; ++half) {
            f32x16 s;
#pragma unroll
            for (int i = 0; i < 16; ++i) s[i] = 0.f;
#pragma unroll
            for (int ks = 0; ks < 4; ++ks) s = MFMA32(kf[ks], qf[ks], s);
#pragma unroll
            for (int ss = 0; ss < 2; ++ss) { const int vs = rowoff + (((4 * half + 2 * ss + hh) ^ swz) << 4);
#pragma unroll
                for (int db = 0; db < 4; ++db) vf[ss * 4 + db] = *(const LAS bf16x8*)(vb_ + vs + (32 * db) * 128); }
            __builtin_amdgcn_sched_barrier(0);
            softmax_half(s, btab, t * 64 + 32 * half, q0w, r, hh, cs, m, lsum, O);
            if (half == 0) {
#pragma unroll
                for (int ks = 0; ks < 4; ++ks) kf[ks] = *(const LAS bf16x8*)(Kb + kc + 32 * 128 + kso[ks]);
            } else if (t + 1 < NT) {
#pragma unroll
                for (int ks = 0; ks < 4; ++ks) kf[ks] = *(const LAS bf16x8*)(Kb + kn + kso[ks]);
            }
            __builtin_amdgcn_sched_barrier(0);
#pragma unroll
            for (int ss = 0; ss < 2; ++ss) {
                const bf16x8 pf = pack8(s, ss);
#pragma unroll
                for (int db = 0; db < 4; ++db) O[db] = MFMA32(vf[ss * 4 + db], pf, O[db]);
            }
        }
        asm volatile("s_waitcnt vmcnt(0)" ::: "memory");
        __syncthreads();
        const int tmp = kc; kc = kn; kn = kw; kw = tmp;
    }
    const float lt = lsum + __shfl_xor(lsum, 32), inv = 1.0f / lt;
#pragma unroll
    for (int db = 0; db < 4; ++db) O[db] *= inv;
}
DI void diffattn_item(const Params& p, int l, int item, LAS unsigned char* lds) {
    int tid = tidx(); asm volatile("" : "+v"(tid)); const int wave = __builtin_amdgcn_readfirstlane(tid >> 6), lane = tid & 63, r = lane & 31, hh = lane >> 5;
    const int qt = item >> 3, h = item & 7, q0w = qt * 256 + wave * 32;
    LAS float* btab = (LAS float*)(lds + LDS_MAIN);
    const float* bias = (const float*)(p.ws + WS_BIAS) + (24 + h) * 2049;
    for (int i = tid; i < 2049; i += NTHR) btab[i] = bias[i];
    const float* dl = p.in[I_DLAM] + l * 256;
    float d01 = 0.f, d23 = 0.f;
    for (int i = 0; i < 64; ++i) { d01 += dl[i] * dl[64 + i]; d23 += dl[128 + i] * dl[192 + i]; }
    const float lam_init = 0.8f - 0.6f * expf(-0.3f * (float)l);
    const float lam = expf(d01) - expf(d23) + lam_init;
    const bf16_t* proj = (const bf16_t*)(p.ws + WS_PROJ); const bf16_t* vtc = (const bf16_t*)(p.ws + WS_VTC);
    f32x16 O0[4];
    const int q = q0w + r;
    float* ctmp = (float*)(p.ws + WS_CTMP) + (size_t)q * 1024 + h * 128 + 4 * hh;
    diff_flash2(proj, vtc, h, 0, q0w, lds, btab, O0);
#pragma unroll
    for (int db = 0; db < 4; ++db)
#pragma unroll
        for (int i4 = 0; i4 < 4; ++i4) { f32x4 o = {O0[db][4 * i4], O0[db][4 * i4 + 1], O0[db][4 * i4 + 2], O0[db][4 * i4 + 3]}; *(f32x4*)(ctmp + 32 * db + 8 * i4) = o; }
    diff_flash2(proj, vtc, h, 1, q0w, lds, btab, O0);
    float ss = 0.f;
#pragma unroll
    for (int db = 0; db < 4; ++db)
#pragma unroll
        for (int i4 = 0; i4 < 4; ++i4) { const f32x4 o0 = *(const f32x4*)(ctmp + 32 * db + 8 * i4);
#pragma unroll
            for (int e = 0; e < 4; ++e) { const float o = o0[e] - lam * O0[db][4 * i4 + e]; O0[db][4 * i4 + e] = o; ss += o * o; } }
    ss += __shfl_xor(ss, 32);
    const float rn = rsqrtf(ss * (1.0f / 128.0f) + 1e-6f) * (1.0f - lam_init);
    const float* dg = p.in[I_DG] + l * 128;
    bf16_t* cout = (bf16_t*)(p.ws + WS_BR) + (size_t)2 * S * 1024;
#pragma unroll
    for (int db = 0; db < 4; ++db)
#pragma unroll
        for (int i4 = 0; i4 < 4; ++i4) {
            const int d0 = 32 * db + 8 * i4 + 4 * hh;
            const f32x4 g4 = *(const f32x4*)(dg + d0);
            const u32x2 gt = *(const u32x2*)(proj + (size_t)q * NIN + C_CGATE + h * 128 + d0);
            const float y0 = O0[db][4 * i4 + 0] * rn * g4[0] * silu_f(bflo(gt[0])), y1 = O0[db][4 * i4 + 1] * rn * g4[1] * silu_f(bfhi(gt[0]));
            const float y2 = O0[db][4 * i4 + 2] * rn * g4[2] * silu_f(bflo(gt[1])), y3 = O0[db][4 * i4 + 3] * rn * g4[3] * silu_f(bfhi(gt[1]));
            u32x2 o = {pk2(y0, y1), pk2(y2, y3)};
            *(u32x2*)(cout + (size_t)q * 1024 + h * 128 + d0) = o;
        }
    __syncthreads();
}

DI void mixA_wave_item(const Params& p, int wi, int lane, const LAS float* tb) {
    asm volatile("" : "+v"(lane));
    const int g = wi >> 11, rem = wi & 2047, h = rem >> 8, qb = rem & 255;
    const int sh = 2 * g, n = S >> sh, nbq = 256 >> sh, res = qb / nbq, m0 = (qb % nbq) * 32;
    const int r = lane & 31, hh = lane >> 5;
    const bf16_t* proj = (const bf16_t*)(p.ws + WS_PROJ);
    const int qpos = ((m0 + r) << sh) + res;
    bf16x8 qf[8];
    { const bf16_t* qp = proj + (size_t)qpos * NIN + g * 3072 + h * 128 + 8 * hh;
#pragma unroll
      for (int ks = 0; ks < 8; ++ks) qf[ks] = *(const bf16x8*)(qp + 16 * ks); }
    f32x16 O[4];
#pragma unroll
    for (int db = 0; db < 4; ++db)
#pragma unroll
        for (int i = 0; i < 16; ++i) O[db][i] = 0.f;
    float m = -1e30f, lsum = 0.f;
    const float cs = 0.08838834764831845f * LOG2E;
    const LAS float* tbl = tb + 31 - r + 4 * hh;
    const bf16_t* vt = (const bf16_t*)(p.ws + WS_VTA) + (size_t)((g * 8 + h) * 128) * S + res * n;
    bf16x8 kf[8];
    { const int mk0r = m0 - 64; const int mk0 = (mk0r >= 0 && mk0r < n) ? mk0r : m0;
      const bf16_t* kp = proj + (size_t)(((mk0 + r) << sh) + res) * NIN + g * 3072 + 1024 + h * 128 + 8 * hh;
#pragma unroll
      for (int ks = 0; ks < 8; ++ks) kf[ks] = *(const bf16x8*)(kp + 16 * ks); }
#pragma unroll 1
    for (int kb = 0; kb < 5; ++kb) {
        const int mk0r = m0 - 64 + 32 * kb;
        const bool blk_ok = (mk0r >= 0) && (mk0r < n);
        const int mk0 = blk_ok ? mk0r : m0;
        bf16x8 vfr[2][4];
#pragma unroll
        for (int sidx = 0; sidx < 2; ++sidx)
#pragma unroll
            for (int db = 0; db < 4; ++db) {
                const bf16_t* vp = vt + (size_t)(32 * db + r) * S + mk0 + 16 * sidx + 4 * hh;
                const s16x4 lo = *(const s16x4*)vp, hi = *(const s16x4*)(vp + 8);
                vfr[sidx][db] = __builtin_shufflevector(lo, hi, 0, 1, 2, 3, 4, 5, 6, 7);
            }
        __builtin_amdgcn_sched_barrier(0);
        f32x16 s;
#pragma unroll
        for (int i = 0; i < 16; ++i) s[i] = 0.f;
#pragma unroll
        for (int ks = 0; ks < 8; ++ks) s = MFMA32(kf[ks], qf[ks], s);
        if (kb < 4) {
            const int nk0r = m0 - 64 + 32 * (kb + 1); const int nk0 = (nk0r >= 0 && nk0r < n) ? nk0r : m0;
            const bf16_t* kp = proj + (size_t)(((nk0 + r) << sh) + res) * NIN + g * 3072 + 1024 + h * 128 + 8 * hh;
#pragma unroll
            for (int ks = 0; ks < 8; ++ks) kf[ks] = *(const bf16x8*)(kp + 16 * ks);
        }
        __builtin_amdgcn_sched_barrier(0);
        float mx = -INFINITY;
#pragma unroll
        for (int i = 0; i < 16; ++i) { const int rel = mk0r + crow(i, hh) - (m0 + r); const bool valid = blk_ok && (rel <= 64) && (rel >= -64);
            const float bv = tbl[32 * kb + (i & 3) + 8 * (i >> 2)];
            const float v = valid ? (s[i] * cs + bv) : -INFINITY; s[i] = v; mx = fmaxf(mx, v); }
        mx = fmaxf(mx, __shfl_xor(mx, 32));
        const float mnew = fmaxf(m, mx), alpha = __builtin_amdgcn_exp2f(m - mnew);
        m = mnew;
        float rs = 0.f;
#pragma unroll
        for (int i = 0; i < 16; ++i) { s[i] = __builtin_amdgcn_exp2f(s[i] - mnew); rs += s[i]; }
        lsum = lsum * alpha + rs;
#pragma unroll
        for (int db = 0; db < 4; ++db) O[db] *= alpha;
#pragma unroll
        for (int sidx = 0; sidx < 2; ++sidx) {
            const bf16x8 pf = pack8(s, sidx);
#pragma unroll
            for (int db = 0; db < 4; ++db) O[db] = MFMA32(vfr[sidx][db], pf, O[db]);
        }
    }
    const float lt = lsum + __shfl_xor(lsum, 32), inv = 1.0f / lt;
    float* oa = (float*)(p.ws + WS_OA) + ((size_t)g * S + qpos) * 1024 + h * 128;
#pragma unroll
    for (int db = 0; db < 4; ++db)
#pragma unroll
        for (int i4 = 0; i4 < 4; ++i4) {
            const int d0 = 32 * db + 8 * i4 + 4 * hh;
            f32x4 o = {O[db][4 * i4] * inv, O[db][4 * i4 + 1] * inv, O[db][4 * i4 + 2] * inv, O[db][4 * i4 + 3] * inv};
            *(f32x4*)(oa + d0) = o;
        }
    if (hh == 0) ((float*)(p.ws + WS_LSEA))[((size_t)g * S + qpos) * 8 + h] = m + __log2f(lt);
}

DI void phase_post(const Params& p, LAS unsigned char* lds) {
    const int tid = tidx();
    const bf16_t* proj = (const bf16_t*)(p.ws + WS_PROJ);
    bf16_t* aout = (bf16_t*)(p.ws + WS_BR); bf16_t* bout = aout + (size_t)S * 1024;
    const float* oa = (const float*)(p.ws + WS_OA); const float* lse = (const float*)(p.ws + WS_LSEA);
    for (int idx0 = blockIdx.x * NTHR + tid; idx0 < S * 256; idx0 += 4 * gridDim.x * NTHR) {
        float l0[4], l1[4], l2[4]; f32x4 o0[4], o1[4], o2[4]; u32x2 gt[4];
#pragma unroll
        for (int u = 0; u < 4; ++u) { const int idx = idx0 + u * gridDim.x * NTHR; const int pos = idx >> 8, c4 = idx & 255, h = c4 >> 5, col = c4 * 4;
            l0[u] = lse[((size_t)0 * S + pos) * 8 + h]; l1[u] = lse[((size_t)1 * S + pos) * 8 + h]; l2[u] = lse[((size_t)2 * S + pos) * 8 + h];
            o0[u] = *(const f32x4*)(oa + ((size_t)0 * S + pos) * 1024 + col); o1[u] = *(const f32x4*)(oa + ((size_t)1 * S + pos) * 1024 + col); o2[u] = *(const f32x4*)(oa + ((size_t)2 * S + pos) * 1024 + col);
            gt[u] = *(const u32x2*)(proj + (size_t)pos * NIN + C_AGATE + col); }
#pragma unroll
        for (int u = 0; u < 4; ++u) { const int idx = idx0 + u * gridDim.x * NTHR; const int pos = idx >> 8, c4 = idx & 255, col = c4 * 4;
            const float mx = fmaxf(l0[u], fmaxf(l1[u], l2[u]));
            const float w0 = __builtin_amdgcn_exp2f(l0[u] - mx), w1 = __builtin_amdgcn_exp2f(l1[u] - mx), w2 = __builtin_amdgcn_exp2f(l2[u] - mx);
            const float inv = __builtin_amdgcn_rcpf(w0 + w1 + w2);
            const f32x4 o = (o0[u] * w0 + o1[u] * w1 + o2[u] * w2) * inv;
            u32x2 ov = {pk2(o[0] * silu_f(bflo(gt[u][0])), o[1] * silu_f(bfhi(gt[u][0]))), pk2(o[2] * silu_f(bflo(gt[u][1])), o[3] * silu_f(bfhi(gt[u][1])))};
            *(u32x2*)(aout + (size_t)pos * 1024 + col) = ov; }
    }
    LAS float* tile = (LAS float*)lds;
    const float* z2t = (const float*)(p.ws + WS_Z2T);
    for (int it = blockIdx.x; it < 128 * 16; it += gridDim.x) {
        const int t0 = (it >> 4) * 64, c0 = (it & 15) * 64;
        __syncthreads();
#pragma unroll
        for (int k = 0; k < 2; ++k) { const int e = tid + NTHR * k; const int ci = e >> 4, t4 = (e & 15) * 4;
            const f32x4 v = *(const f32x4*)(z2t + (size_t)(c0 + ci) * S + t0 + t4);
            tile[ci * 65 + t4] = v[0]; tile[ci * 65 + t4 + 1] = v[1]; tile[ci * 65 + t4 + 2] = v[2]; tile[ci * 65 + t4 + 3] = v[3]; }
        __syncthreads();
#pragma unroll
        for (int k = 0; k < 2; ++k) { const int e = tid + NTHR * k; const int ti = e >> 4, cc = (e & 15) * 4;
            const u32x2 gt = *(const u32x2*)(proj + (size_t)(t0 + ti) * NIN + C_BGATE + c0 + cc);
            const float y0 = tile[(cc + 0) * 65 + ti] * silu_f(bflo(gt[0])), y1 = tile[(cc + 1) * 65 + ti] * silu_f(bfhi(gt[0]));
            const float y2 = tile[(cc + 2) * 65 + ti] * silu_f(bflo(gt[1])), y3 = tile[(cc + 3) * 65 + ti] * silu_f(bfhi(gt[1]));
            u32x2 ov = {pk2(y0, y1), pk2(y2, y3)};
            *(u32x2*)(bout + (size_t)(t0 + ti) * 1024 + c0 + cc) = ov; }
    }
    __syncthreads();
}

#ifndef REP_GEMMIN
#define REP_GEMMIN 1
#endif
#ifndef REP_DIFF
#define REP_DIFF 1
#endif
#ifndef REP_HYENA
#define REP_HYENA 1
#endif
#ifndef REP_MIXA
#define REP_MIXA 1
#endif
#ifndef REP_PRO
#define REP_PRO 1
#endif
#ifndef REP_SPEC
#define REP_SPEC 1
#endif
#ifndef REP_MISC
#define REP_MISC 1
#endif
#ifndef REP_PROJ
#define REP_PROJ 1
#endif
constexpr int NPH = 3 + 6 * DEPTH + 1;
typedef const Params __attribute__((address_space(4)))* ParamsK;
DI Params ldp(ParamsK pc) {
    asm volatile("" : "+s"(pc));
    Params q;
#pragma unroll
    for (int i = 0; i < 18; ++i) q.in[i] = pc->in[i];
    q.out = pc->out; q.ws = pc->ws; q.ph_lo = pc->ph_lo; q.ph_hi = pc->ph_hi;
    return q;
}
DI void run_phase(ParamsK pc, int ph, LAS unsigned char* lds) {
    if (ph == 0) { for (int rep = 0; rep < REP_PRO; ++rep) { const Params p = ldp(pc); phase_prologue(p, lds); __syncthreads(); } return; }
    if (ph == 1) { const Params p = ldp(pc); phase_tgen(p); return; }
    if (ph == 2) { for (int rep = 0; rep < REP_SPEC; ++rep) { const Params p = ldp(pc); for (int it = blockIdx.x; it < DEPTH * 2 * 512; it += gridDim.x) spectra_item(p, it, lds); } return; }
    if (ph == NPH - 1) { const Params p = ldp(pc); phase_rmsnorm((const float*)(p.ws + WS_X), p.in[I_FINALG], nullptr, p.out); return; }
    const int l = (ph - 3) / 6, sp = (ph - 3) % 6;
    if (sp == 0) { for (int rep = 0; rep < REP_MISC; ++rep) { const Params p = ldp(pc); phase_rmsnorm((l == 0) ? p.in[I_X] : (const float*)(p.ws + WS_X), p.in[I_NORMG] + l * D, (bf16_t*)(p.ws + WS_H), nullptr); } return; }
    if (sp == 1) {
        const Params p = ldp(pc);
        pg8::Gemm g{(const bf16_t*)(p.ws + WS_H), (const bf16_t*)(p.ws + WS_WIN) + (size_t)l * NIN * D, S, NIN, D};
        pg8::StaticOrder so; so.init(S, NIN, gridDim.x, blockIdx.x);
        EpiIn e{(bf16_t*)(p.ws + WS_PROJ), (bf16_t*)(p.ws + WS_VTA), (bf16_t*)(p.ws + WS_VTC), (float*)(p.ws + WS_BINT), lds + 131072};
#pragma unroll 1
        for (int rep = 0; rep < REP_GEMMIN; ++rep) { pg8::gemm_phase(lds, g, so, e); __syncthreads(); }
        return;
    }
    if (sp == 2) {
#pragma unroll 1
        for (int it = blockIdx.x; it < 256 + 512 + 768; it += gridDim.x) {
            int l2 = l; asm volatile("" : "+s"(l2));
            const Params p = ldp(pc);
            if (it < 256) { for (int rep = 0; rep < REP_DIFF; ++rep) diffattn_item(p, l2, it, lds); }
            else if (it < 768) { for (int rep = 0; rep < REP_HYENA; ++rep) hyena_item(p, l2, it - 256, lds); }
            else {
                const int tid2 = tidx(), wi0 = (it - 768) * NWAVES, g = wi0 >> 11, h = (wi0 & 2047) >> 8;
                LAS float* tb = (LAS float*)lds;
                __syncthreads();
                if (tid2 < 192) { const int rel = tid2 - 95; float v = 0.f;
                    if (rel >= -64 && rel <= 64) v = ((const float*)(p.ws + WS_BIAS))[(g * 8 + h) * 2049 + min(max(rel << (2 * g), -1024), 1024) + 1024];
                    tb[tid2] = v; }
                __syncthreads();
                for (int rep = 0; rep < REP_MIXA; ++rep) mixA_wave_item(p, wi0 + (tid2 >> 6), tid2 & 63, tb);
            }
        }
        return;
    }
    if (sp == 3) { for (int rep = 0; rep < REP_MISC; ++rep) { const Params p = ldp(pc); phase_post(p, lds); } return; }
    if (sp == 4) {
#pragma unroll 1
        for (int rep = 0; rep < REP_PROJ; ++rep) {
            const Params p = ldp(pc);
            pg8::Gemm g{(const bf16_t*)(p.ws + WS_BR), (const bf16_t*)(p.ws + WS_WPR) + (size_t)(l * 3) * D * 1024, 3 * S, 3 * D, 1024};
            ProjOrder po; po.so.init(S, D, gridDim.x, blockIdx.x);
            EpiProj e{(const bf16_t*)(p.ws + WS_PROJ), p.in[I_MERGEB] + (size_t)l * 3 * D, (float*)(p.ws + WS_YF), (bf16_t*)(p.ws + WS_YB)};
            pg8::gemm_phase(lds, g, po, e);
            __syncthreads();
        }
        return;
    }
    {
        const Params p = ldp(pc);
        pg8::Gemm g{(const bf16_t*)(p.ws + WS_YB), (const bf16_t*)(p.ws + WS_WOUT) + (size_t)l * D * D, S, D, D};
        pg8::StaticOrder so; so.init(S, D, gridDim.x, blockIdx.x);
        EpiOut e{(l == 0) ? p.in[I_X] : (const float*)(p.ws + WS_X), (float*)(p.ws + WS_X)};
#pragma unroll 1
        for (int rep = 0; rep < ((l == 0) ? REP_MISC : 1); ++rep) { pg8::gemm_phase(lds, g, so, e); __syncthreads(); }
    }
}


#define XB_TMO      128
#define XB_XCNT(j)  (256  + 64 * (j))
#define XB_XSUB(j)  (1280 + 64 * (j))
#define XB_XGEN(j)  (2304 + 64 * (j))
#define XB_TOP      3328
#define XB_TOPGEN   3392
#define XCD_BAR_WORDS 3456
#define XB_SPIN_CAP (1u << 18)
DI unsigned xb_ld(unsigned* p)              { return __hip_atomic_load(p, __ATOMIC_RELAXED, __HIP_MEMORY_SCOPE_AGENT); }
DI unsigned xb_add(unsigned* p, unsigned v) { return __hip_atomic_fetch_add(p, v, __ATOMIC_RELAXED, __HIP_MEMORY_SCOPE_AGENT); }
DI unsigned xb_xcc_id() { return (unsigned)__builtin_amdgcn_s_getreg((3 << 11) | 20) & 0xFu; }
#define XB_SPIN(cond, bar) do { unsigned _sp = 0; while (cond) { __builtin_amdgcn_s_sleep(1); \
    if ((++_sp & 255u) == 0u) { if (xb_ld(&(bar)[XB_TMO])) break; if (_sp > XB_SPIN_CAP) { atomicAdd(&(bar)[XB_TMO], 1u); break; } } } } while (0)
struct XcdBarrier { unsigned* bar; unsigned x; volatile LAS unsigned* st; };
DI XcdBarrier xcd_barrier_post(unsigned* bar, volatile LAS unsigned* st) {
    XcdBarrier b; b.bar = bar; b.x = xb_xcc_id(); b.st = st;
    if (threadIdx.x == 0) (void)xb_add(&bar[XB_XCNT(b.x)], 1u);
    return b;
}
DI void xcd_barrier_complete(unsigned* bar, unsigned x, unsigned& nloc, unsigned& nx) {
    const unsigned G = gridDim.x * gridDim.y * gridDim.z;
    unsigned sum, cnt, mine, sp = 0u;
    for (;;) {
        sum = 0u; cnt = 0u; mine = 0u;
#pragma unroll
        for (unsigned j = 0; j < 16; ++j) { const unsigned c = xb_ld(&bar[XB_XCNT(j)]); sum += c; cnt += (c > 0u) ? 1u : 0u; mine = (j == x) ? c : mine; }
        if (sum == G) break;
        __builtin_amdgcn_s_sleep(1);
        if ((++sp & 255u) == 0u) { if (xb_ld(&bar[XB_TMO])) break; if (sp > XB_SPIN_CAP) { atomicAdd(&bar[XB_TMO], 1u); break; } }
    }
    nloc = mine > 0u ? mine : 1u; nx = cnt > 0u ? cnt : 1u;
}
DI void xcd_barrier(const XcdBarrier& b) {
    asm volatile("s_waitcnt vmcnt(0)" ::: "memory");
    __syncthreads();
    if (threadIdx.x == 0) {
        unsigned* bar = b.bar;
        __builtin_amdgcn_s_waitcnt(0);
        unsigned nloc = b.st[0], nx = b.st[1];
        if (nloc == 0u) { xcd_barrier_complete(bar, b.x, nloc, nx); b.st[0] = nloc; b.st[1] = nx; }
        const unsigned old = xb_add(&bar[XB_XSUB(b.x)], 1u);
        const unsigned gen = old / nloc;
        if (old + 1u == (gen + 1u) * nloc) {
            __builtin_amdgcn_fence(__ATOMIC_RELEASE, "agent");
            asm volatile("s_waitcnt vmcnt(0)" ::: "memory");
            const unsigned og = xb_add(&bar[XB_TOP], 1u);
            const unsigned tg = og / nx;
            if (og + 1u == (tg + 1u) * nx) xb_add(&bar[XB_TOPGEN], 1u);
            else XB_SPIN(xb_ld(&bar[XB_TOPGEN]) == tg, bar);
            __builtin_amdgcn_fence(__ATOMIC_ACQUIRE, "agent");
            xb_add(&bar[XB_XGEN(b.x)], 1u);
            asm volatile("s_waitcnt vmcnt(0)" ::: "memory");
        } else {
            XB_SPIN(xb_ld(&bar[XB_XGEN(b.x)]) == gen, bar);
            __builtin_amdgcn_fence(__ATOMIC_ACQUIRE, "agent");
            asm volatile("s_waitcnt vmcnt(0)" ::: "memory");
        }
    }
    __syncthreads();
}

__global__ void __launch_bounds__(512, 2) mega_kernel(Params p) {
#if defined(__HIP_DEVICE_COMPILE__)
    extern __shared__ __attribute__((aligned(16))) unsigned char shm[];
    LAS unsigned char* lds = (LAS unsigned char*)shm;
    cg::grid_group grid = cg::this_grid();
    const int ph_lo = p.ph_lo, ph_hi = p.ph_hi;
    volatile LAS unsigned* st = (volatile LAS unsigned*)(lds + LDS_BYTES - 16);
    if (threadIdx.x == 0) { st[0] = 0u; st[1] = 0u; }
    __syncthreads();
    const XcdBarrier xb = xcd_barrier_post((unsigned*)(p.ws + WS_BAR), st);
#pragma unroll 1
    for (int ph = ph_lo; ph < ph_hi; ++ph) {
        ParamsK pc = (ParamsK)__builtin_amdgcn_kernarg_segment_ptr();
        run_phase(pc, ph, lds);
        if (ph + 1 < ph_hi) { if (ph == ph_lo) grid.sync(); else xcd_barrier(xb); }
    }
#endif
}

#ifndef N_LAUNCH_MODE
#define N_LAUNCH_MODE 1
#endif
extern "C" void kernel_launch(void* const* d_in, const int* in_sizes, int n_in, void* d_out, int out_size, void* d_ws, size_t ws_size, hipStream_t stream) {
    static int grid = 0;
    if (grid == 0) {
        int dev = 0, cus = 0;
        if (hipGetDevice(&dev) != hipSuccess || hipDeviceGetAttribute(&cus, hipDeviceAttributeMultiprocessorCount, dev) != hipSuccess) { fprintf(stderr, "kernel_launch: device query failed\n"); grid = -1; return; }
        if (hipFuncSetAttribute((const void*)mega_kernel, hipFuncAttributeMaxDynamicSharedMemorySize, LDS_BYTES) != hipSuccess) { fprintf(stderr, "kernel_launch: hipFuncSetAttribute failed\n"); grid = -1; return; }
        int per_cu = 0;
        if (hipOccupancyMaxActiveBlocksPerMultiprocessor(&per_cu, (const void*)mega_kernel, NTHR, LDS_BYTES) != hipSuccess || per_cu < 1) { fprintf(stderr, "kernel_launch: occupancy query says %d\n", per_cu); (void)hipGetLastError(); }
        if (n_in != 18 || ws_size < WS_END) { fprintf(stderr, "kernel_launch: n_in %d ws %zu (need %zu)\n", n_in, ws_size, (size_t)WS_END); grid = -1; return; }
        grid = cus;
    }
    if (grid < 0) return;
    Params p{};
    for (int i = 0; i < 18; ++i) p.in[i] = (const float*)d_in[i];
    p.out = (float*)d_out; p.ws = (unsigned char*)d_ws;
    if (hipMemsetAsync((unsigned char*)d_ws + WS_BAR, 0, 16384, stream) != hipSuccess) { fprintf(stderr, "kernel_launch: memset of barrier words failed\n"); return; }
#if N_LAUNCH_MODE == 1
    p.ph_lo = 0; p.ph_hi = NPH;
    void* args[] = {&p};
    hipError_t e = hipLaunchCooperativeKernel((const void*)mega_kernel, dim3(grid), dim3(NTHR), args, LDS_BYTES, stream);
    if (e != hipSuccess) fprintf(stderr, "cooperative launch failed: %s (grid %d)\n", hipGetErrorString(e), grid);
#else
    for (int ph = 0; ph < NPH; ++ph) {
        p.ph_lo = ph; p.ph_hi = ph + 1;
        hipLaunchKernelGGL(mega_kernel, dim3(grid), dim3(NTHR), LDS_BYTES, stream, p);
    }
#endif
}
```

Baseline: 8.559 ms.

## Tile projection buffer by 256-column panels, software-pipeline diff attention, batch norm/post loops

The projection workspace is re-laid out as 256-column panels (panel, row, col), so each per-head slice of keys and queries becomes a contiguous stride-256 stream instead of a row stride of NIN. All readers and the GEMM epilogue are updated to match. The differential-attention inner loop now overlaps the next QK MFMA with the current exp2 softmax using sched barriers, and drops the unused older flash path. RMSNorm processes two rows per wave and the Hyena post-transpose handles four tiles per block to raise memory-level parallelism, at the cost of more registers and LDS.

```diff
diff --git a/kernel.hip b/kernel.hip
--- a/kernel.hip
+++ b/kernel.hip
@@ -51,6 +51,8 @@
 constexpr size_t WS_BAR  = WS_CTMP + (size_t)S * 1024 * 4;
 constexpr size_t WS_TT   = WS_BAR + 16384;
 constexpr size_t WS_END  = WS_TT + (size_t)DEPTH * 4096 * S * 4;
+
+DI size_t PIDX(int row, int col) { return ((size_t)(col >> 8) * S + row) * 256 + (col & 255); }
 
 struct Params {
     const float* in[18];
@@ -186,7 +188,7 @@
 #pragma unroll
             for (int ai = 0; ai < 2; ++ai)
 #pragma unroll
-                for (int m = 0; m < 4; ++m) { bf16_t* rp = proj + (size_t)(row0 + ai * 128 + m * 16) * NIN + col0;
+                for (int m = 0; m < 4; ++m) { bf16_t* rp = proj + PIDX(row0 + ai * 128 + m * 16, col0);
 #pragma unroll
                     for (int bj = 0; bj < 2; ++bj) { const f32x4 a = acc[ai][bj][m][0], b = acc[ai][bj][m][1];
                         u32x4 o = {pk2(a[0], a[1]), pk2(a[2], a[3]), pk2(b[0], b[1]), pk2(b[2], b[3])}; *(u32x4*)(rp + bj * 128) = o; } }
@@ -266,7 +268,7 @@
                     for (int bj = 0; bj < 2; ++bj)
 #pragma unroll
                         for (int n = 0; n < 2; ++n) { const int col = col0 + bj * 128 + n * 16;
-                            mg[mi][bj][n] = *(const u32x2*)(proj + (size_t)row * NIN + C_MERGE + nb * D + col);
+                            mg[mi][bj][n] = *(const u32x2*)(proj + PIDX(row, C_MERGE + nb * D + col));
                             if (nb > 0) yv[mi][bj][n] = *(const f32x4*)(yf + (size_t)row * D + col); else yv[mi][bj][n] = (f32x4){0.f, 0.f, 0.f, 0.f}; } }
 #pragma unroll
                 for (int mi = 0; mi < 2; ++mi) { const int m = 2 * mp + mi; const int row = row0 + ai * 128 + m * 16;
@@ -771,113 +773,27 @@
 }
 DI void phase_rmsnorm(const float* x, const float* g, bf16_t* hout, float* fout) {
     const int tid = tidx(), wave = tid >> 6, lane = tid & 63;
-    for (int row = blockIdx.x * NWAVES + wave; row < S; row += gridDim.x * NWAVES) {
+    const int gw = blockIdx.x * NWAVES + wave, ngw = gridDim.x * NWAVES;
+    for (int row = gw; row < S; row += 2 * ngw) {
+        const int row2 = row + ngw;
+        const bool has2 = row2 < S;
         const f32x4* xr = (const f32x4*)(x + (size_t)row * D) + lane;
-        f32x4 v[8]; float s = 0.f;
-#pragma unroll
-        for (int j = 0; j < 8; ++j) { v[j] = xr[64 * j]; s += (v[j][0] * v[j][0] + v[j][1] * v[j][1]) + (v[j][2] * v[j][2] + v[j][3] * v[j][3]); }
-        const float rstd = rsqrtf(wave_sum(s) * (1.0f / D) + 1e-6f);
-#pragma unroll
-        for (int j = 0; j < 8; ++j) { const f32x4 gg = ((const f32x4*)g)[lane + 64 * j]; const f32x4 y = v[j] * rstd * gg;
-            if (hout) { u32x2 o = {pk2(y[0], y[1]), pk2(y[2], y[3])}; ((u32x2*)(hout + (size_t)row * D))[lane + 64 * j] = o; }
-            else ((f32x4*)(fout + (size_t)row * D))[lane + 64 * j] = y; }
+        const f32x4* xr2 = (const f32x4*)(x + (size_t)(has2 ? row2 : row) * D) + lane;
+        f32x4 v[8], v2[8]; float s = 0.f, s2 = 0.f;
+#pragma unroll
+        for (int j = 0; j < 8; ++j) { v[j] = xr[64 * j]; v2[j] = xr2[64 * j]; }
+#pragma unroll
+        for (int j = 0; j < 8; ++j) { s += (v[j][0] * v[j][0] + v[j][1] * v[j][1]) + (v[j][2] * v[j][2] + v[j][3] * v[j][3]); s2 += (v2[j][0] * v2[j][0] + v2[j][1] * v2[j][1]) + (v2[j][2] * v2[j][2] + v2[j][3] * v2[j][3]); }
+        const float rstd = rsqrtf(wave_sum(s) * (1.0f / D) + 1e-6f), rstd2 = rsqrtf(wave_sum(s2) * (1.0f / D) + 1e-6f);
+#pragma unroll
+        for (int j = 0; j < 8; ++j) { const f32x4 gg = ((const f32x4*)g)[lane + 64 * j]; const f32x4 y = v[j] * rstd * gg, y2 = v2[j] * rstd2 * gg;
+            if (hout) { u32x2 o = {pk2(y[0], y[1]), pk2(y[2], y[3])}; ((u32x2*)(hout + (size_t)row * D))[lane + 64 * j] = o;
+                if (has2) { u32x2 o2 = {pk2(y2[0], y2[1]), pk2(y2[2], y2[3])}; ((u32x2*)(hout + (size_t)row2 * D))[lane + 64 * j] = o2; } }
+            else { ((f32x4*)(fout + (size_t)row * D))[lane + 64 * j] = y; if (has2) ((f32x4*)(fout + (size_t)row2 * D))[lane + 64 * j] = y2; } }
     }
 }
 
 constexpr int KROW = 144, KBUF = 64 * KROW, VBUF = 128 * KROW;
-DI void qk_half(const LAS unsigned char* kb_, const bf16x8 (&qf)[4], int r, int hh, f32x16& s) {
-#pragma unroll
-    for (int i = 0; i < 16; ++i) s[i] = 0.f;
-#pragma unroll
-    for (int ks = 0; ks < 4; ++ks) { const bf16x8 a = *(const LAS bf16x8*)(kb_ + r * KROW + 32 * ks + 16 * hh); s = MFMA32(a, qf[ks], s); }
-}
-DI void softmax_pv_half(f32x16& s, const LAS unsigned char* vb_, const LAS float* btab, int k0, int q0w, int r, int hh, float cs, float& m, float& lsum, f32x16 (&O)[4]) {
-    const int q = q0w + r;
-    const int relmin = k0 - q0w - 31, relmax = k0 + 31 - q0w;
-    const bool far = (relmin >= 1024 || relmax <= -1024);
-    float bc = 0.f, csx = cs;
-    if (far) { bc = btab[relmin >= 1024 ? 2048 : 0]; }
-    else {
-        if (relmin >= -1024 && relmax <= 1024) {
-            const LAS float* bp = btab + (k0 - q + 1024 + 4 * hh);
-#pragma unroll
-            for (int i = 0; i < 16; ++i) s[i] = s[i] * cs + bp[(i & 3) + 8 * (i >> 2)];
-        } else {
-#pragma unroll
-            for (int i = 0; i < 16; ++i) { const int rel = k0 + crow(i, hh) - q; const int i0 = min(max(rel, -1024), 1024) + 1024; s[i] = s[i] * cs + btab[i0]; }
-        }
-        csx = 1.0f;
-    }
-    float mx = s[0];
-#pragma unroll
-    for (int i = 1; i < 16; ++i) mx = fmaxf(mx, s[i]);
-    mx = mx * csx + bc;
-    mx = fmaxf(mx, __shfl_xor(mx, 32));
-    if (__any(mx > m + 8.0f)) {
-        const float mnew = fmaxf(m, mx), alpha = __builtin_amdgcn_exp2f(m - mnew);
-        m = mnew; lsum *= alpha;
-#pragma unroll
-        for (int db = 0; db < 4; ++db) O[db] *= alpha;
-    }
-    const float c2 = bc - m;
-    float rs0 = 0.f, rs1 = 0.f;
-#pragma unroll
-    for (int i = 0; i < 16; i += 2) { s[i] = __builtin_amdgcn_exp2f(s[i] * csx + c2); s[i + 1] = __builtin_amdgcn_exp2f(s[i + 1] * csx + c2); rs0 += s[i]; rs1 += s[i + 1]; }
-    lsum += rs0 + rs1;
-#pragma unroll
-    for (int ss = 0; ss < 2; ++ss) {
-        const bf16x8 pf = pack8(s, ss);
-#pragma unroll
-        for (int db = 0; db < 4; ++db) {
-            const bf16x8 vf = *(const LAS bf16x8*)(vb_ + (32 * db + r) * KROW + (16 * ss + 8 * hh) * 2);
-            O[db] = MFMA32(vf, pf, O[db]);
-        }
-    }
-}
-DI void diff_flash(const bf16_t* proj, const bf16_t* vtc, int h, int c, int q0w, LAS unsigned char* lds, const LAS float* btab, f32x16 (&O)[4]) {
-    int tid = tidx(); asm volatile("" : "+v"(tid)); const int lane = tid & 63, r = lane & 31, hh = lane >> 5;
-    constexpr int NT = S / 64;
-    bf16x8 qf[4];
-    { const bf16_t* qp = proj + (size_t)(q0w + r) * NIN + C_CQKV + h * 128 + c * 64 + 8 * hh;
-#pragma unroll
-      for (int ks = 0; ks < 4; ++ks) qf[ks] = *(const bf16x8*)(qp + 16 * ks); }
-#pragma unroll
-    for (int db = 0; db < 4; ++db)
-#pragma unroll
-        for (int i = 0; i < 16; ++i) O[db][i] = 0.f;
-    float m = -1e30f, lsum = 0.f;
-    const float cs = 0.125f * LOG2E;
-    const bf16_t* kg = proj + C_CQKV + 1024 + h * 128 + c * 64 + (size_t)(tid >> 3) * NIN + (tid & 7) * 8;
-    const bf16_t* vg = vtc + (size_t)(h * 128 + (tid >> 3)) * S + (tid & 7) * 8;
-    const int kst = (tid >> 3) * KROW + (tid & 7) * 16;
-    LAS unsigned char* Kb = lds; LAS unsigned char* Vb = lds + 3 * KBUF;
-    u32x4 kr = *(const u32x4*)kg, v0 = *(const u32x4*)vg, v1 = *(const u32x4*)(vg + (size_t)64 * S);
-    __syncthreads();
-    *(LAS u32x4*)(Kb + kst) = kr; *(LAS u32x4*)(Vb + kst) = v0; *(LAS u32x4*)(Vb + 64 * KROW + kst) = v1;
-    kr = *(const u32x4*)(kg + (size_t)64 * NIN);
-    *(LAS u32x4*)(Kb + KBUF + kst) = kr;
-    __syncthreads();
-    f32x16 sA, sB;
-    qk_half(Kb, qf, r, hh, sA);
-    int kc = 0, kn = KBUF, kw = 2 * KBUF;
-#pragma unroll 1
-    for (int t = 0; t < NT; ++t) {
-        if (t + 2 < NT) kr = *(const u32x4*)(kg + (size_t)(t + 2) * 64 * NIN);
-        if (t + 1 < NT) { v0 = *(const u32x4*)(vg + (t + 1) * 64); v1 = *(const u32x4*)(vg + (size_t)64 * S + (t + 1) * 64); }
-        const LAS unsigned char* vb_ = Vb + (t & 1) * VBUF;
-        qk_half(Kb + kc + 32 * KROW, qf, r, hh, sB);
-        softmax_pv_half(sA, vb_, btab, t * 64, q0w, r, hh, cs, m, lsum, O);
-        if (t + 1 < NT) qk_half(Kb + kn, qf, r, hh, sA);
-        softmax_pv_half(sB, vb_ + 64, btab, t * 64 + 32, q0w, r, hh, cs, m, lsum, O);
-        if (t + 2 < NT) *(LAS u32x4*)(Kb + kw + kst) = kr;
-        if (t + 1 < NT) { LAS unsigned char* vn = Vb + ((t + 1) & 1) * VBUF; *(LAS u32x4*)(vn + kst) = v0; *(LAS u32x4*)(vn + 64 * KROW + kst) = v1; }
-        __syncthreads();
-        const int tmp = kc; kc = kn; kn = kw; kw = tmp;
-    }
-    const float lt = lsum + __shfl_xor(lsum, 32), inv = 1.0f / lt;
-#pragma unroll
-    for (int db = 0; db < 4; ++db) O[db] *= inv;
-}
 DI void softmax_half(f32x16& s, const LAS float* btab, int k0, int q0w, int r, int hh, float cs, float& m, float& lsum, f32x16 (&O)[4]) {
     const int q = q0w + r;
     const int relmin = k0 - q0w - 31, relmax = k0 + 31 - q0w;
@@ -914,18 +830,49 @@
 constexpr int K3BUF = 64 * 128, V3BUF = 128 * 128;
 DI void dstage_k(const bf16_t* kgl, LAS unsigned char* dst, int wave, int lane) {
     const int row = 8 * wave + (lane >> 3), gseg = (lane & 7) ^ ((row >> 1) & 7);
-    __builtin_amdgcn_global_load_lds((const unsigned*)(kgl + (size_t)row * NIN + gseg * 8), (LAS unsigned*)(dst + wave * 1024), 16, 0, 0);
+    __builtin_amdgcn_global_load_lds((const unsigned*)(kgl + (size_t)row * 256 + gseg * 8), (LAS unsigned*)(dst + wave * 1024), 16, 0, 0);
 }
 DI void dstage_v(const bf16_t* vgl, LAS unsigned char* dst, int wave, int lane) {
 #pragma unroll
     for (int k = 0; k < 2; ++k) { const int ii = 2 * wave + k, row = 8 * ii + (lane >> 3), gseg = (lane & 7) ^ ((row >> 1) & 7);
         __builtin_amdgcn_global_load_lds((const unsigned*)(vgl + (size_t)row * S + gseg * 8), (LAS unsigned*)(dst + ii * 1024), 16, 0, 0); }
 }
+DI void sm_max_phase(f32x16& s, const LAS float* btab, int k0, int q0w, int r, int hh, float cs, float& m, float& lsum, f32x16 (&O)[4], float& csx, float& c2) {
+    const int q = q0w + r;
+    const int relmin = k0 - q0w - 31, relmax = k0 + 31 - q0w;
+    float bc = 0.f; csx = cs;
+    if (relmin >= 1024 || relmax <= -1024) { bc = btab[relmin >= 1024 ? 2048 : 0]; }
+    else {
+        if (relmin >= -1024 && relmax <= 1024) {
+            const LAS float* bp = btab + (k0 - q + 1024 + 4 * hh);
+#pragma unroll
+            for (int i = 0; i < 16; ++i) s[i] = s[i] * cs + bp[(i & 3) + 8 * (i >> 2)];
+        } else {
+#pragma unroll
+            for (int i = 0; i < 16; ++i) { const int rel = k0 + crow(i, hh) - q; const int i0 = min(max(rel, -1024), 1024) + 1024; s[i] = s[i] * cs + btab[i0]; }
+        }
+        csx = 1.0f;
+    }
+    float mx = s[0];
+#pragma unroll
+    for (int i = 1; i < 16; ++i) mx = fmaxf(mx, s[i]);
+    mx = mx * csx + bc;
+    mx = fmaxf(mx, __shfl_xor(mx, 32));
+    if (__any(mx > m + 8.0f)) {
+        const float mnew = fmaxf(m, mx), alpha = __builtin_amdgcn_exp2f(m - mnew);
+        m = mnew; lsum *= alpha;
+#pragma unroll
+        for (int db = 0; db < 4; ++db) O[db] *= alpha;
+    }
+    c2 = bc - m;
+}
+#define DF_EXP2(i0) do { s[i0] = __builtin_amdgcn_exp2f(s[i0] * csx + c2); s[(i0) + 1] = __builtin_amdgcn_exp2f(s[(i0) + 1] * csx + c2); rs0 += s[i0]; rs1 += s[(i0) + 1]; } while (0)
+#define DF_FENCE __builtin_amdgcn_sched_barrier(0)
 DI void diff_flash2(const bf16_t* proj, const bf16_t* vtc, int h, int c, int q0w, LAS unsigned char* lds, const LAS float* btab, f32x16 (&O)[4]) {
     int tid = tidx(); asm volatile("" : "+v"(tid)); const int lane = tid & 63, r = lane & 31, hh = lane >> 5, wave = __builtin_amdgcn_readfirstlane(tid >> 6);
     constexpr int NT = S / 64;
     bf16x8 qf[4];
-    { const bf16_t* qp = proj + (size_t)(q0w + r) * NIN + C_CQKV + h * 128 + c * 64 + 8 * hh;
+    { const bf16_t* qp = proj + PIDX(q0w + r, C_CQKV + h * 128 + c * 64 + 8 * hh);
 #pragma unroll
       for (int ks = 0; ks < 4; ++ks) qf[ks] = *(const bf16x8*)(qp + 16 * ks); }
 #pragma unroll
@@ -934,53 +881,61 @@
         for (int i = 0; i < 16; ++i) O[db][i] = 0.f;
     float m = -1e30f, lsum = 0.f;
     const float cs = 0.125f * LOG2E;
-    const bf16_t* kg = proj + C_CQKV + 1024 + h * 128 + c * 64;
+    const bf16_t* kg = proj + PIDX(0, C_CQKV + 1024 + h * 128 + c * 64);
     const bf16_t* vg = vtc + (size_t)(h * 128) * S;
     LAS unsigned char* Kb = lds; LAS unsigned char* Vb = lds + 3 * K3BUF;
     __syncthreads();
-    dstage_k(kg, Kb, wave, lane); dstage_v(vg, Vb, wave, lane); dstage_k(kg + (size_t)64 * NIN, Kb + K3BUF, wave, lane);
+    dstage_k(kg, Kb, wave, lane); dstage_v(vg, Vb, wave, lane); dstage_k(kg + (size_t)64 * 256, Kb + K3BUF, wave, lane);
     asm volatile("s_waitcnt vmcnt(0)" ::: "memory");
     __syncthreads();
     const int swz = (r >> 1) & 7, rowoff = r * 128;
-    int kso[4], vso[2];
+    int kso[4];
 #pragma unroll
     for (int ks = 0; ks < 4; ++ks) kso[ks] = rowoff + (((2 * ks + hh) ^ swz) << 4);
     bf16x8 kf[4], vf[8];
-#pragma unroll
-    for (int ks = 0; ks < 4; ++ks) kf[ks] = *(const LAS bf16x8*)(Kb + kso[ks]);
+    f32x16 s, sn;
+#pragma unroll
+    for (int i = 0; i < 16; ++i) s[i] = 0.f;
+#pragma unroll
+    for (int ks = 0; ks < 4; ++ks) { kf[ks] = *(const LAS bf16x8*)(Kb + kso[ks]); }
+#pragma unroll
+    for (int ks = 0; ks < 4; ++ks) s = MFMA32(kf[ks], qf[ks], s);
     int kc = 0, kn = K3BUF, kw = 2 * K3BUF;
 #pragma unroll 1
     for (int t = 0; t < NT; ++t) {
-        if (t + 2 < NT) dstage_k(kg + (size_t)(t + 2) * 64 * NIN, Kb + kw, wave, lane);
+        if (t + 2 < NT) dstage_k(kg + (size_t)(t + 2) * 64 * 256, Kb + kw, wave, lane);
         if (t + 1 < NT) dstage_v(vg + (t + 1) * 64, Vb + ((t + 1) & 1) * V3BUF, wave, lane);
         const LAS unsigned char* vb_ = Vb + (t & 1) * V3BUF;
 #pragma unroll
         for (int half = 0; half < 2; ++half) {
-            f32x16 s;
-#pragma unroll
-            for (int i = 0; i < 16; ++i) s[i] = 0.f;
-#pragma unroll
-            for (int ks = 0; ks < 4; ++ks) s = MFMA32(kf[ks], qf[ks], s);
 #pragma unroll
             for (int ss = 0; ss < 2; ++ss) { const int vs = rowoff + (((4 * half + 2 * ss + hh) ^ swz) << 4);
 #pragma unroll
                 for (int db = 0; db < 4; ++db) vf[ss * 4 + db] = *(const LAS bf16x8*)(vb_ + vs + (32 * db) * 128); }
-            __builtin_amdgcn_sched_barrier(0);
-            softmax_half(s, btab, t * 64 + 32 * half, q0w, r, hh, cs, m, lsum, O);
-            if (half == 0) {
-#pragma unroll
-                for (int ks = 0; ks < 4; ++ks) kf[ks] = *(const LAS bf16x8*)(Kb + kc + 32 * 128 + kso[ks]);
-            } else if (t + 1 < NT) {
-#pragma unroll
-                for (int ks = 0; ks < 4; ++ks) kf[ks] = *(const LAS bf16x8*)(Kb + kn + kso[ks]);
-            }
-            __builtin_amdgcn_sched_barrier(0);
-#pragma unroll
-            for (int ss = 0; ss < 2; ++ss) {
-                const bf16x8 pf = pack8(s, ss);
-#pragma unroll
-                for (int db = 0; db < 4; ++db) O[db] = MFMA32(vf[ss * 4 + db], pf, O[db]);
-            }
+            const bool have_next = (half == 0) || (t + 1 < NT);
+            { const LAS unsigned char* kbase = (half == 0) ? (Kb + kc + 32 * 128) : (Kb + kn);
+              if (have_next) {
+#pragma unroll
+                  for (int ks = 0; ks < 4; ++ks) kf[ks] = *(const LAS bf16x8*)(kbase + kso[ks]); } }
+            float csx, c2;
+            sm_max_phase(s, btab, t * 64 + 32 * half, q0w, r, hh, cs, m, lsum, O, csx, c2);
+            float rs0 = 0.f, rs1 = 0.f;
+#pragma unroll
+            for (int i = 0; i < 16; ++i) sn[i] = 0.f;
+            DF_FENCE;
+            sn = MFMA32(kf[0], qf[0], sn); DF_EXP2(0); DF_FENCE;
+            sn = MFMA32(kf[1], qf[1], sn); DF_EXP2(2); DF_FENCE;
+            sn = MFMA32(kf[2], qf[2], sn); DF_EXP2(4); DF_FENCE;
+            sn = MFMA32(kf[3], qf[3], sn); DF_EXP2(6); DF_FENCE;
+            const bf16x8 pf0 = pack8(s, 0);
+            O[0] = MFMA32(vf[0], pf0, O[0]); DF_EXP2(8); DF_FENCE;
+            O[1] = MFMA32(vf[1], pf0, O[1]); DF_EXP2(10); DF_FENCE;
+            O[2] = MFMA32(vf[2], pf0, O[2]); DF_EXP2(12); DF_FENCE;
+            O[3] = MFMA32(vf[3], pf0, O[3]); DF_EXP2(14); DF_FENCE;
+            const bf16x8 pf1 = pack8(s, 1);
+            O[0] = MFMA32(vf[4], pf1, O[0]); O[1] = MFMA32(vf[5], pf1, O[1]); O[2] = MFMA32(vf[6], pf1, O[2]); O[3] = MFMA32(vf[7], pf1, O[3]);
+            lsum += rs0 + rs1;
+            s = sn;
         }
         asm volatile("s_waitcnt vmcnt(0)" ::: "memory");
         __syncthreads();
@@ -990,6 +945,8 @@
 #pragma unroll
     for (int db = 0; db < 4; ++db) O[db] *= inv;
 }
+#undef DF_EXP2
+#undef DF_FENCE
 DI void diffattn_item(const Params& p, int l, int item, LAS unsigned char* lds) {
     int tid = tidx(); asm volatile("" : "+v"(tid)); const int wave = __builtin_amdgcn_readfirstlane(tid >> 6), lane = tid & 63, r = lane & 31, hh = lane >> 5;
     const int qt = item >> 3, h = item & 7, q0w = qt * 256 + wave * 32;
@@ -1028,7 +985,7 @@
         for (int i4 = 0; i4 < 4; ++i4) {
             const int d0 = 32 * db + 8 * i4 + 4 * hh;
             const f32x4 g4 = *(const f32x4*)(dg + d0);
-            const u32x2 gt = *(const u32x2*)(proj + (size_t)q * NIN + C_CGATE + h * 128 + d0);
+            const u32x2 gt = *(const u32x2*)(proj + PIDX(q, C_CGATE + h * 128 + d0));
             const float y0 = O0[db][4 * i4 + 0] * rn * g4[0] * silu_f(bflo(gt[0])), y1 = O0[db][4 * i4 + 1] * rn * g4[1] * silu_f(bfhi(gt[0]));
             const float y2 = O0[db][4 * i4 + 2] * rn * g4[2] * silu_f(bflo(gt[1])), y3 = O0[db][4 * i4 + 3] * rn * g4[3] * silu_f(bfhi(gt[1]));
             u32x2 o = {pk2(y0, y1), pk2(y2, y3)};
@@ -1045,7 +1002,7 @@
     const bf16_t* proj = (const bf16_t*)(p.ws + WS_PROJ);
     const int qpos = ((m0 + r) << sh) + res;
     bf16x8 qf[8];
-    { const bf16_t* qp = proj + (size_t)qpos * NIN + g * 3072 + h * 128 + 8 * hh;
+    { const bf16_t* qp = proj + PIDX(qpos, g * 3072 + h * 128 + 8 * hh);
 #pragma unroll
       for (int ks = 0; ks < 8; ++ks) qf[ks] = *(const bf16x8*)(qp + 16 * ks); }
     f32x16 O[4];
@@ -1059,7 +1016,7 @@
     const bf16_t* vt = (const bf16_t*)(p.ws + WS_VTA) + (size_t)((g * 8 + h) * 128) * S + res * n;
     bf16x8 kf[8];
     { const int mk0r = m0 - 64; const int mk0 = (mk0r >= 0 && mk0r < n) ? mk0r : m0;
-      const bf16_t* kp = proj + (size_t)(((mk0 + r) << sh) + res) * NIN + g * 3072 + 1024 + h * 128 + 8 * hh;
+      const bf16_t* kp = proj + PIDX(((mk0 + r) << sh) + res, g * 3072 + 1024 + h * 128 + 8 * hh);
 #pragma unroll
       for (int ks = 0; ks < 8; ++ks) kf[ks] = *(const bf16x8*)(kp + 16 * ks); }
 #pragma unroll 1
@@ -1084,7 +1041,7 @@
         for (int ks = 0; ks < 8; ++ks) s = MFMA32(kf[ks], qf[ks], s);
         if (kb < 4) {
             const int nk0r = m0 - 64 + 32 * (kb + 1); const int nk0 = (nk0r >= 0 && nk0r < n) ? nk0r : m0;
-            const bf16_t* kp = proj + (size_t)(((nk0 + r) << sh) + res) * NIN + g * 3072 + 1024 + h * 128 + 8 * hh;
+            const bf16_t* kp = proj + PIDX(((nk0 + r) << sh) + res, g * 3072 + 1024 + h * 128 + 8 * hh);
 #pragma unroll
             for (int ks = 0; ks < 8; ++ks) kf[ks] = *(const bf16x8*)(kp + 16 * ks);
         }
@@ -1134,7 +1091,7 @@
         for (int u = 0; u < 4; ++u) { const int idx = idx0 + u * gridDim.x * NTHR; const int pos = idx >> 8, c4 = idx & 255, h = c4 >> 5, col = c4 * 4;
             l0[u] = lse[((size_t)0 * S + pos) * 8 + h]; l1[u] = lse[((size_t)1 * S + pos) * 8 + h]; l2[u] = lse[((size_t)2 * S + pos) * 8 + h];
             o0[u] = *(const f32x4*)(oa + ((size_t)0 * S + pos) * 1024 + col); o1[u] = *(const f32x4*)(oa + ((size_t)1 * S + pos) * 1024 + col); o2[u] = *(const f32x4*)(oa + ((size_t)2 * S + pos) * 1024 + col);
-            gt[u] = *(const u32x2*)(proj + (size_t)pos * NIN + C_AGATE + col); }
+            gt[u] = *(const u32x2*)(proj + PIDX(pos, C_AGATE + col)); }
 #pragma unroll
         for (int u = 0; u < 4; ++u) { const int idx = idx0 + u * gridDim.x * NTHR; const int pos = idx >> 8, c4 = idx & 255, col = c4 * 4;
             const float mx = fmaxf(l0[u], fmaxf(l1[u], l2[u]));
@@ -1146,21 +1103,32 @@
     }
     LAS float* tile = (LAS float*)lds;
     const float* z2t = (const float*)(p.ws + WS_Z2T);
-    for (int it = blockIdx.x; it < 128 * 16; it += gridDim.x) {
-        const int t0 = (it >> 4) * 64, c0 = (it & 15) * 64;
+    for (int it0 = blockIdx.x * 4; it0 < 128 * 16; it0 += gridDim.x * 4) {
         __syncthreads();
-#pragma unroll
-        for (int k = 0; k < 2; ++k) { const int e = tid + NTHR * k; const int ci = e >> 4, t4 = (e & 15) * 4;
-            const f32x4 v = *(const f32x4*)(z2t + (size_t)(c0 + ci) * S + t0 + t4);
-            tile[ci * 65 + t4] = v[0]; tile[ci * 65 + t4 + 1] = v[1]; tile[ci * 65 + t4 + 2] = v[2]; tile[ci * 65 + t4 + 3] = v[3]; }
+        f32x4 v[4][2];
+#pragma unroll
+        for (int u = 0; u < 4; ++u) { const int it = it0 + u, t0 = (it >> 4) * 64, c0 = (it & 15) * 64;
+#pragma unroll
+            for (int k = 0; k < 2; ++k) { const int e = tid + NTHR * k; const int ci = e >> 4, t4 = (e & 15) * 4; v[u][k] = *(const f32x4*)(z2t + (size_t)(c0 + ci) * S + t0 + t4); } }
+#pragma unroll
+        for (int u = 0; u < 4; ++u)
+#pragma unroll
+            for (int k = 0; k < 2; ++k) { const int e = tid + NTHR * k; const int ci = e >> 4, t4 = (e & 15) * 4; LAS float* d = tile + u * 4160 + ci * 65 + t4;
+                d[0] = v[u][k][0]; d[1] = v[u][k][1]; d[2] = v[u][k][2]; d[3] = v[u][k][3]; }
         __syncthreads();
-#pragma unroll
-        for (int k = 0; k < 2; ++k) { const int e = tid + NTHR * k; const int ti = e >> 4, cc = (e & 15) * 4;
-            const u32x2 gt = *(const u32x2*)(proj + (size_t)(t0 + ti) * NIN + C_BGATE + c0 + cc);
-            const float y0 = tile[(cc + 0) * 65 + ti] * silu_f(bflo(gt[0])), y1 = tile[(cc + 1) * 65 + ti] * silu_f(bfhi(gt[0]));
-            const float y2 = tile[(cc + 2) * 65 + ti] * silu_f(bflo(gt[1])), y3 = tile[(cc + 3) * 65 + ti] * silu_f(bfhi(gt[1]));
-            u32x2 ov = {pk2(y0, y1), pk2(y2, y3)};
-            *(u32x2*)(bout + (size_t)(t0 + ti) * 1024 + c0 + cc) = ov; }
+        u32x2 gt[4][2];
+#pragma unroll
+        for (int u = 0; u < 4; ++u) { const int it = it0 + u, t0 = (it >> 4) * 64, c0 = (it & 15) * 64;
+#pragma unroll
+            for (int k = 0; k < 2; ++k) { const int e = tid + NTHR * k; const int ti = e >> 4, cc = (e & 15) * 4; gt[u][k] = *(const u32x2*)(proj + PIDX(t0 + ti, C_BGATE + c0 + cc)); } }
+#pragma unroll
+        for (int u = 0; u < 4; ++u) { const int it = it0 + u, t0 = (it >> 4) * 64, c0 = (it & 15) * 64;
+#pragma unroll
+            for (int k = 0; k < 2; ++k) { const int e = tid + NTHR * k; const int ti = e >> 4, cc = (e & 15) * 4; const LAS float* sp = tile + u * 4160 + cc * 65 + ti;
+                const float y0 = sp[0] * silu_f(bflo(gt[u][k][0])), y1 = sp[65] * silu_f(bfhi(gt[u][k][0]));
+                const float y2 = sp[130] * silu_f(bflo(gt[u][k][1])), y3 = sp[195] * silu_f(bfhi(gt[u][k][1]));
+                u32x2 ov = {pk2(y0, y1), pk2(y2, y3)};
+                *(u32x2*)(bout + (size_t)(t0 + ti) * 1024 + c0 + cc) = ov; } }
     }
     __syncthreads();
 }
```

After: 8.388 ms. 1.02x faster.
